# Kernel optimization log

Hardware: AMD Instinct MI355X
Metric: run time of the kernel (lower is better)

Reference implementation:

```python
"""Hybrid bidirectional encoder block: parallel mLSTM + 2-D neighbourhood-attention mixers, gated merge, squared-ReLU MLP.

Inputs : x (BATCH, SEQ, D_MODEL) float32 plus learned parameters (see setup_inputs).
Output : (BATCH, SEQ, D_MODEL), the residual stream after DEPTH layers with the 16 meta tokens dropped.
"""
import jax, jax.numpy as jnp
from jax import lax

D_MODEL = 1024
BATCH = 4
SEQ = 4096
DEPTH = 1

N_META = 16
GRID_W = 64
M_HEADS = 4
M_DV = 256
M_DK = 128
M_INNER = M_HEADS * M_DV
M_CONV = 3
M_CHUNK = 64
NA_HEADS = 8
NA_DH = 64
NA_INNER = NA_HEADS * NA_DH
NA_WIN_H_MAX = 8
NA_WIN_W = 16
NA_SEG_W = NA_WIN_W
NA_REGION_W = 2 * NA_WIN_W
N_BRANCH = 2
D_FF = 4 * D_MODEL
EPS = 1e-6
NEG_LOG_GATE = -1e9
OFF_MX = 0
OFF_MO = OFF_MX + M_INNER
OFF_MG = OFF_MO + M_INNER
OFF_Q = OFF_MG + 4 * M_HEADS
OFF_K = OFF_Q + NA_INNER
OFF_V = OFF_K + NA_INNER
OFF_G = OFF_V + NA_INNER
D_IN_PROJ = OFF_G + N_BRANCH * D_MODEL


def rms_norm(x, g):
    xf = x.astype(jnp.float32)
    y = xf * lax.rsqrt(jnp.mean(jnp.square(xf), axis=-1, keepdims=True) + EPS)
    return (y * g.astype(jnp.float32)).astype(x.dtype)


def centred_depthwise_conv(x, w):
    k = w.shape[0]
    return lax.conv_general_dilated(x, w.astype(x.dtype), (1,), [(k // 2, k // 2)],
                                    dimension_numbers=('NWC', 'WIO', 'NWC'),
                                    feature_group_count=x.shape[-1])


def mlstm_chunkwise(q, k, v, log_i, log_f):
    """Stabilised chunkwise-parallel mLSTM, one direction.
    q, k: [B,H,Lp,dk]; v: [B,H,Lp,dv]; log_i, log_f: [B,H,Lp] (float32). Returns h: [B,H,Lp,dv].
    State (C, n) is stored scaled by exp(-m): true C = exp(m) * C."""
    B, H, Lp, dk = q.shape
    dv = v.shape[-1]
    nc = Lp // M_CHUNK
    chunk = lambda a: jnp.moveaxis(a.reshape(B, H, nc, M_CHUNK, *a.shape[3:]), 2, 0)
    causal = jnp.tril(jnp.ones((M_CHUNK, M_CHUNK), dtype=bool))

    def step(carry, inp):
        C, n, m = carry
        qt, kt, vt, li, lf = inp
        b = jnp.cumsum(lf, axis=-1)
        d = jnp.where(causal, b[..., :, None] - b[..., None, :] + li[..., None, :], -jnp.inf)
        m_inter = b + m[..., None]
        m_t = jnp.maximum(m_inter, jnp.max(d, axis=-1))
        w_inter = jnp.exp(m_inter - m_t)
        s = jnp.einsum('bhtd,bhsd->bhts', qt, kt) * jnp.exp(d - m_t[..., None])
        num = w_inter[..., None] * jnp.einsum('bhtd,bhde->bhte', qt, C) + jnp.einsum('bhts,bhse->bhte', s, vt)
        den = w_inter * jnp.einsum('bhtd,bhd->bht', qt, n) + jnp.sum(s, axis=-1)
        h = num / jnp.maximum(jnp.abs(den), jnp.exp(-m_t))[..., None]
        b_end = b[..., -1]
        a = b_end[..., None] - b + li
        m_new = jnp.maximum(b_end + m, jnp.max(a, axis=-1))
        decay = jnp.exp(b_end + m - m_new)
        kw = kt * jnp.exp(a - m_new[..., None])[..., None]
        C_new = decay[..., None, None] * C + jnp.einsum('bhsd,bhse->bhde', kw, vt)
        n_new = decay[..., None] * n + jnp.sum(kw, axis=2)
        return (C_new, n_new, m_new), h

    init = (jnp.zeros((B, H, dk, dv), jnp.float32), jnp.zeros((B, H, dk), jnp.float32),
            jnp.zeros((B, H), jnp.float32))
    _, hs = lax.scan(step, init, (chunk(q), chunk(k), chunk(v), chunk(log_i), chunk(log_f)))
    return jnp.moveaxis(hs, 0, 2).reshape(B, H, Lp, dv)


def mlstm_bidirectional(q, k, v, gates):
    """q,k: [B,H,L,dk], v: [B,H,L,dv], gates: [B,L,4,H] pre-activations (i_fwd, f_fwd, i_bwd, f_bwd).
    Left-pads so the meta tokens form their own leading chunk; pad slots carry i=0, f=1."""
    n_pad = M_CHUNK - N_META
    pad_t = lambda a: jnp.pad(a, ((0, 0), (0, 0), (n_pad, 0), (0, 0)))
    qp, kp, vp = pad_t(q), pad_t(k), pad_t(v)
    g = jnp.transpose(gates, (0, 2, 3, 1))
    pad_g = lambda a, c: jnp.pad(a, ((0, 0), (0, 0), (n_pad, 0)), constant_values=c)
    li_f = pad_g(g[:, 0], NEG_LOG_GATE)
    lf_f = pad_g(jax.nn.log_sigmoid(g[:, 1]), 0.0)
    li_b = pad_g(g[:, 2], NEG_LOG_GATE)
    lf_b = pad_g(jax.nn.log_sigmoid(g[:, 3]), 0.0)
    h_f = mlstm_chunkwise(qp, kp, vp, li_f, lf_f)
    ft = lambda a: jnp.flip(a, axis=2)
    h_b = ft(mlstm_chunkwise(ft(qp), ft(kp), ft(vp), jnp.flip(li_b, -1), jnp.flip(lf_b, -1)))
    return (h_f + h_b)[:, :, n_pad:]


def neighbourhood_attention(q, k, v, rpb, meta_bias, rows):
    """q,k,v: [B,H,L,dh] (meta tokens first). Real tokens attend to a clamped min(8,ROWS) x 16 grid window
    (gathered per query row-block of 16 columns) plus the 16 meta keys; meta queries attend to meta keys."""
    B, H, _, dh = q.shape
    qm, km, vm = q[:, :, :N_META], k[:, :, :N_META], v[:, :, :N_META]
    qr, kr, vr = q[:, :, N_META:], k[:, :, N_META:], v[:, :, N_META:]
    wh = min(NA_WIN_H_MAX, rows)
    n_seg = GRID_W // NA_SEG_W
    nk = wh * NA_REGION_W
    seg = jnp.arange(n_seg)
    qcols = seg[:, None] * NA_SEG_W + jnp.arange(NA_SEG_W)[None, :]
    reg0 = jnp.clip(seg * NA_SEG_W - NA_WIN_W // 2, 0, GRID_W - NA_REGION_W)
    kcols = reg0[:, None] + jnp.arange(NA_REGION_W)[None, :]
    win0 = jnp.clip(qcols - NA_WIN_W // 2, 0, GRID_W - NA_WIN_W)
    col_ok = (kcols[:, None, :] >= win0[..., None]) & (kcols[:, None, :] < win0[..., None] + NA_WIN_W)
    mask = jnp.broadcast_to(col_ok[:, :, None, :], (n_seg, NA_SEG_W, wh, NA_REGION_W)).reshape(n_seg, NA_SEG_W, nk)
    dc = jnp.clip(kcols[:, None, :] - qcols[..., None], -(NA_WIN_W - 1), NA_WIN_W - 1) + NA_WIN_W - 1
    mb = meta_bias.astype(jnp.float32)

    def row_block(r):
        r0 = jnp.clip(r - wh // 2, 0, rows - wh)
        krows = r0 + jnp.arange(wh)
        dr = krows - r + NA_WIN_H_MAX - 1
        bias = rpb[:, dr[None, None, :, None], dc[:, :, None, :]].reshape(H, n_seg, NA_SEG_W, nk)
        kidx = (krows[None, :, None] * GRID_W + kcols[:, None, :]).reshape(-1)
        qidx = (r * GRID_W + qcols).reshape(-1)
        qb = jnp.take(qr, qidx, axis=2).reshape(B, H, n_seg, NA_SEG_W, dh)
        kb = jnp.take(kr, kidx, axis=2).reshape(B, H, n_seg, nk, dh)
        vb = jnp.take(vr, kidx, axis=2).reshape(B, H, n_seg, nk, dh)
        s_loc = jnp.einsum('bhnqd,bhnkd->bhnqk', qb, kb).astype(jnp.float32) + bias.astype(jnp.float32)
        s_loc = jnp.where(mask, s_loc, -jnp.inf)
        s_met = jnp.einsum('bhnqd,bhmd->bhnqm', qb, km).astype(jnp.float32) + mb[:, None, None, :]
        p = jax.nn.softmax(jnp.concatenate([s_loc, s_met], axis=-1), axis=-1).astype(v.dtype)
        return (jnp.einsum('bhnqk,bhnkd->bhnqd', p[..., :nk], vb)
                + jnp.einsum('bhnqm,bhmd->bhnqd', p[..., nk:], vm))

    o_r = lax.map(row_block, jnp.arange(rows))
    o_r = jnp.moveaxis(o_r, 0, 2).reshape(B, H, rows * GRID_W, dh)
    s_mm = jnp.einsum('bhqd,bhmd->bhqm', qm, km).astype(jnp.float32) + mb[:, None, :]
    o_m = jnp.einsum('bhqm,bhmd->bhqd', jax.nn.softmax(s_mm, axis=-1).astype(v.dtype), vm)
    return jnp.concatenate([o_m, o_r], axis=2)


def setup_inputs(seed: int = 0) -> dict:
    key = jax.random.key(seed)
    ks = jax.random.split(key, 24)
    nrm = lambda kk, shape, scale: jax.random.normal(kk, shape, jnp.float32) * scale
    f_bias = jnp.linspace(3.0, 6.0, M_HEADS, dtype=jnp.float32)
    gate_b = jnp.stack([nrm(ks[6], (M_HEADS,), 0.1),
                        f_bias + nrm(ks[7], (M_HEADS,), 0.1),
                        nrm(ks[8], (M_HEADS,), 0.1),
                        f_bias + nrm(ks[9], (M_HEADS,), 0.1)])
    return {
        'x': nrm(ks[0], (BATCH, SEQ, D_MODEL), 1.0),
        'meta_tokens': nrm(ks[1], (N_META, D_MODEL), 1.0),
        'norm1_g': 1.0 + nrm(ks[2], (D_MODEL,), 0.02),
        'w_in': nrm(ks[3], (D_MODEL, D_IN_PROJ), D_MODEL ** -0.5),
        'mlstm_conv_w': nrm(ks[4], (M_CONV, 1, M_INNER), M_CONV ** -0.5),
        'mlstm_conv_b': nrm(ks[5], (M_INNER,), 0.02),
        'mlstm_wq': nrm(ks[10], (M_HEADS, M_DV, M_DK), M_DV ** -0.5),
        'mlstm_wk': nrm(ks[11], (M_HEADS, M_DV, M_DK), M_DV ** -0.5),
        'mlstm_gate_b': gate_b,
        'mlstm_norm_g': 1.0 + nrm(ks[12], (M_HEADS, M_DV), 0.02),
        'mlstm_skip': 1.0 + nrm(ks[13], (M_INNER,), 0.02),
        'na_q_norm_g': 1.0 + nrm(ks[14], (NA_DH,), 0.02),
        'na_k_norm_g': 1.0 + nrm(ks[15], (NA_DH,), 0.02),
        'na_rpb': nrm(ks[16], (NA_HEADS, 2 * NA_WIN_H_MAX - 1, 2 * NA_WIN_W - 1), 0.02),
        'na_meta_bias': nrm(ks[17], (NA_HEADS, N_META), 0.02),
        'w_branch_a': nrm(ks[18], (M_INNER, D_MODEL), M_INNER ** -0.5),
        'w_branch_b': nrm(ks[19], (NA_INNER, D_MODEL), NA_INNER ** -0.5),
        'w_out': nrm(ks[20], (D_MODEL, D_MODEL), D_MODEL ** -0.5),
        'norm2_g': 1.0 + nrm(ks[21], (D_MODEL,), 0.02),
        'w_ff1': nrm(ks[22], (D_MODEL, D_FF), D_MODEL ** -0.5),
        'w_ff2': nrm(ks[23], (D_FF, D_MODEL), D_FF ** -0.5),
    }


def reference(x, meta_tokens, norm1_g, w_in, mlstm_conv_w, mlstm_conv_b, mlstm_wq, mlstm_wk,
              mlstm_gate_b, mlstm_norm_g, mlstm_skip, na_q_norm_g, na_k_norm_g, na_rpb, na_meta_bias,
              w_branch_a, w_branch_b, w_out, norm2_g, w_ff1, w_ff2):
    B, S, D = x.shape
    rows = S // GRID_W
    L = N_META + S
    h = jnp.concatenate([jnp.broadcast_to(meta_tokens[None].astype(x.dtype), (B, N_META, D)), x], axis=1)
    for _ in range(DEPTH):
        xn = rms_norm(h, norm1_g)
        u = xn @ w_in
        xm = u[..., OFF_MX:OFF_MO]
        xc = jax.nn.silu(centred_depthwise_conv(xm, mlstm_conv_w) + mlstm_conv_b)
        xch = xc.reshape(B, L, M_HEADS, M_DV)
        q_m = jnp.einsum('blhe,hed->bhld', xch, mlstm_wq).astype(jnp.float32)
        k_m = jnp.einsum('blhe,hed->bhld', xch, mlstm_wk).astype(jnp.float32) * (M_DK ** -0.5)
        v_m = xm.reshape(B, L, M_HEADS, M_DV).transpose(0, 2, 1, 3).astype(jnp.float32)
        gates = (u[..., OFF_MG:OFF_Q].reshape(B, L, 4, M_HEADS) + mlstm_gate_b).astype(jnp.float32)
        h_m = mlstm_bidirectional(q_m, k_m, v_m, gates)
        h_m = h_m * lax.rsqrt(jnp.mean(jnp.square(h_m), axis=-1, keepdims=True) + EPS)
        h_m = h_m * mlstm_norm_g.astype(jnp.float32)[None, :, None, :]
        h_m = h_m.transpose(0, 2, 1, 3).reshape(B, L, M_INNER).astype(x.dtype)
        y_a = jax.nn.sigmoid(u[..., OFF_MO:OFF_MG]) * (h_m + mlstm_skip * xc)
        q_n = rms_norm(u[..., OFF_Q:OFF_K].reshape(B, L, NA_HEADS, NA_DH), na_q_norm_g).transpose(0, 2, 1, 3) * (NA_DH ** -0.5)
        k_n = rms_norm(u[..., OFF_K:OFF_V].reshape(B, L, NA_HEADS, NA_DH), na_k_norm_g).transpose(0, 2, 1, 3)
        v_n = u[..., OFF_V:OFF_G].reshape(B, L, NA_HEADS, NA_DH).transpose(0, 2, 1, 3)
        o_n = neighbourhood_attention(q_n, k_n, v_n, na_rpb, na_meta_bias, rows)
        y_b = o_n.transpose(0, 2, 1, 3).reshape(B, L, NA_INNER)
        g_a = jax.nn.sigmoid(u[..., OFF_G:OFF_G + D_MODEL])
        g_b = jax.nn.sigmoid(u[..., OFF_G + D_MODEL:OFF_G + 2 * D_MODEL])
        mix = g_a * (y_a @ w_branch_a) + g_b * (y_b @ w_branch_b)
        h = h + mix @ w_out
        z = rms_norm(h, norm2_g) @ w_ff1
        h = h + jnp.square(jax.nn.relu(z)) @ w_ff2
    return h[:, N_META:]
```

## Files before the change

kernel.hip:

```cpp
#include <hip/hip_runtime.h>
#include <cstdio>
#include <cstdint>

namespace pg8 {
#define PG8_LAS __attribute__((address_space(3)))
typedef unsigned short bf16_t;
typedef short bf16x8 __attribute__((ext_vector_type(8)));
typedef float f32x4 __attribute__((ext_vector_type(4)));
typedef unsigned u32x4 __attribute__((ext_vector_type(4)));
typedef unsigned u32x2 __attribute__((ext_vector_type(2)));
constexpr int BM = 256, BK = 64, HALF = 128, HTB = HALF * BK * 2  , STAGE_BYTES = 8 * HTB, NXCD = 8, WGM = 8;

__host__ __device__ __forceinline__ int lds_byte(int r, int c) { const int st = (r >> 4) * 2 + (c >> 5), rr = r & 15, cc = c & 31, ob = rr * 64 + cc * 2; return st * 1024 + (ob ^ (((ob >> 9) & 1) << 5)); }
__host__ __device__ __forceinline__ void stage_rc(int b, int& R, int& C) { const int st = b / 1024, sb = b % 1024, swz = sb ^ (((sb >> 9) & 1) << 5); R = (st >> 1) * 16 + swz / 64; C = (st & 1) * 32 + (swz % 64) / 2; }
__host__ __device__ __forceinline__ int perm32(int rho) { const int n = rho >> 4, i = rho & 15; return 8 * (i >> 2) + 4 * n + (i & 3); }

struct Unit { int pm, pn; };
struct Gemm { const bf16_t* A; const bf16_t* Bt; int K, lda, ldb, a_pn_cols; const bf16_t* A1; const bf16_t* A2; int plane_tiles; };

struct StaticOrder {
    int nM, nN, nwg, G, c;
    __host__ __device__ void init(int M, int N, int G_, int c_) { nM = M / BM; nN = N / BM; nwg = nM * nN; G = G_; c = c_; }
    __host__ __device__ bool next(int i, Unit& u) const {
        const long L = (long)i * G + c; if (L >= nwg) return false;
        int wgid = (int)L; { const int q = nwg / NXCD, r = nwg % NXCD, xcd = wgid % NXCD, off = wgid / NXCD; wgid = (xcd < r ? xcd * (q + 1) : r * (q + 1) + (xcd - r) * q) + off; }
        const int nig = WGM * nN, gid = wgid / nig, fm = gid * WGM, gsz = (nM - fm) < WGM ? (nM - fm) : WGM;
        u.pm = fm + ((wgid % nig) % gsz); u.pn = (wgid % nig) / gsz; return true;
    }
};

typedef float f32x2_t __attribute__((ext_vector_type(2))); typedef __bf16 bf16x2_t __attribute__((ext_vector_type(2)));
__device__ __forceinline__ unsigned cvt_pk_safe(float lo, float hi) { f32x2_t v = {lo, hi}; bf16x2_t b = __builtin_convertvector(v, bf16x2_t); return __builtin_bit_cast(unsigned, b); }
__device__ __forceinline__ unsigned cvt_pk_bf16(float lo, float hi) { unsigned r; asm volatile("v_cvt_pk_bf16_f32 %0, %1, %2" : "=v"(r) : "v"(lo), "v"(hi)); return r; }

template <class Epi, class Sched, bool ALIGN_EPI = false, bool SP2 = false>
__device__ __forceinline__ void gemm_phase(PG8_LAS unsigned char* lds, const Gemm g, const Sched& S, const Epi& E) {
    const int tid = threadIdx.x, wid = __builtin_amdgcn_readfirstlane(tid >> 6), lane = tid & 63, wr = wid >> 2, wc = wid & 3, fr = lane & 15, fq = lane >> 4;
    const int K = g.K, nt = K / BK;
    unsigned voffA[2], voffB[2];
#pragma unroll
    for (int i = 0; i < 2; ++i) { int R, C; stage_rc(tid * 16 + i * 8192, R, C); const int Rb = Epi::PERM ? ((R & ~31) + perm32(R & 31)) : R;
        voffA[i] = (unsigned)(R * g.lda + C) * 2u; voffB[i] = (unsigned)(Rb * g.ldb + C) * 2u; }
    const size_t kstep = (size_t)(BK * 2);
    const size_t hstepA = (size_t)HALF * g.lda * 2, hstepB = (size_t)HALF * g.ldb * 2;
    const size_t tstepA = 2 * hstepA, tstepB = 2 * hstepB;
    const size_t pnA = (size_t)g.a_pn_cols * 2;
    const unsigned ldsw = (unsigned)wid * 1024u;
    const int aoff = lds_byte(wr * 64 + fr, fq * 8), boff = lds_byte(wc * 32 + fr, fq * 8);
#define PG8_SA(b, h) (((b) * 2 + (h)) * HTB)
#define PG8_SB(b, h) ((4 + (b) * 2 + (h)) * HTB)
#define PG8_STAGE(bufoff, gbase, voff) do { _Pragma("unroll") for (int _i = 0; _i < 2; ++_i) \
        __builtin_amdgcn_global_load_lds((const unsigned*)((const char*)(gbase) + (voff)[_i]), (PG8_LAS unsigned*)(lds + (bufoff) + ldsw + _i * 8192), 16, 0, 0); } while (0)
#define PG8_LDA(dst, b, h) do { _Pragma("unroll") for (int m = 0; m < 4; ++m) _Pragma("unroll") for (int k = 0; k < 2; ++k) dst[m][k] = *(const PG8_LAS bf16x8*)(lds + PG8_SA(b, h) + aoff + m * 2048 + k * 1024); } while (0)
#define PG8_LDB(dst, b, h) do { _Pragma("unroll") for (int n = 0; n < 2; ++n) _Pragma("unroll") for (int k = 0; k < 2; ++k) dst[n][k] = *(const PG8_LAS bf16x8*)(lds + PG8_SB(b, h) + boff + n * 2048 + k * 1024); } while (0)
#define PG8_MMA(ai, bj, At, Bt) do { __builtin_amdgcn_s_setprio(1); _Pragma("unroll") for (int m = 0; m < 4; ++m) _Pragma("unroll") for (int n = 0; n < 2; ++n) _Pragma("unroll") for (int k = 0; k < 2; ++k) \
        acc[ai][bj][m][n] = __builtin_amdgcn_mfma_f32_16x16x32_bf16(Bt[n][k], At[m][k], acc[ai][bj][m][n], 0, 0, 0); __builtin_amdgcn_s_setprio(0); } while (0)
#define PG8_WAIT_V(n) asm volatile("s_waitcnt vmcnt(" #n ")" ::: "memory")
#define PG8_WAIT_L(n) asm volatile("s_waitcnt lgkmcnt(" #n ")" ::: "memory")
#define PG8_BAR __builtin_amdgcn_s_barrier()
#define PG8_SCHED __builtin_amdgcn_sched_barrier(0)
    Unit cur, nxt; int ui = 0;
    if (!S.next(0, cur)) return;
    f32x4 acc[2][2][4][2];
#pragma unroll
    for (int a = 0; a < 2; ++a)
#pragma unroll
        for (int b = 0; b < 2; ++b)
#pragma unroll
            for (int m = 0; m < 4; ++m)
#pragma unroll
                for (int n = 0; n < 2; ++n) acc[a][b][m][n] = (f32x4){0.f, 0.f, 0.f, 0.f};
    bf16x8 At[4][2], B0[2][2], B1[2][2];
    const int pt = g.plane_tiles; const long long pj1 = (const char*)g.A1 - (const char*)g.A - (long long)pt * (long long)kstep, pj2 = (const char*)g.A2 - (const char*)g.A - 2ll * pt * (long long)kstep;
#define PG8_AT(base, t) ((base) + (size_t)(t) * kstep + (((t) >= pt) ? (((t) >= 2 * pt) ? pj2 : pj1) : 0ll))
    const char* cA = (const char*)g.A + (size_t)cur.pm * tstepA + (size_t)cur.pn * pnA; const char* cB = (const char*)g.Bt + (size_t)cur.pn * tstepB;
    if constexpr (SP2) {
        PG8_STAGE(PG8_SB(0, 0), cB, voffB); PG8_STAGE(PG8_SB(0, 1), cB + hstepB, voffB); PG8_STAGE(PG8_SA(0, 0), cA, voffA); PG8_STAGE(PG8_SA(0, 1), cA + hstepA, voffA);
        if (wr == 1) PG8_BAR;
        PG8_WAIT_V(2); PG8_BAR;
        PG8_STAGE(PG8_SB(1, 0), cB + kstep, voffB); PG8_STAGE(PG8_SA(1, 0), cA + kstep, voffA); PG8_STAGE(PG8_SB(1, 1), cB + hstepB + kstep, voffB);
        PG8_WAIT_V(6); PG8_BAR;
    } else {
        PG8_STAGE(PG8_SB(0, 0), cB, voffB); PG8_STAGE(PG8_SA(0, 0), cA, voffA); PG8_STAGE(PG8_SB(0, 1), cB + hstepB, voffB); PG8_STAGE(PG8_SA(0, 1), cA + hstepA, voffA);
        if (wr == 1) PG8_BAR;
        PG8_WAIT_V(4); PG8_BAR;
        PG8_STAGE(PG8_SB(1, 0), cB + kstep, voffB); PG8_STAGE(PG8_SA(1, 0), cA + kstep, voffA); PG8_STAGE(PG8_SB(1, 1), cB + hstepB + kstep, voffB);
        PG8_WAIT_V(6); PG8_BAR;
    }
    for (;;) {
        const bool has_next = S.next(ui + 1, nxt);
        const char* nA = has_next ? (const char*)g.A + (size_t)nxt.pm * tstepA + (size_t)nxt.pn * pnA : cA; const char* nB = has_next ? (const char*)g.Bt + (size_t)nxt.pn * tstepB : cB;
        for (int t = 0; t < nt; t += 2) {
            const bool last = (t == nt - 2);
            if constexpr (Epi::MID_T >= 0) { if (t == Epi::MID_T) E.mid(acc, cur, wr, wc, fr, fq); }
            const char* a1 = PG8_AT(cA, t + 1);
            const char* a2 = last ? nA : PG8_AT(cA, t + 2); const char* b2 = last ? nB : cB + (size_t)(t + 2) * kstep;
            const char* a3 = a2 + kstep; const char* b3 = b2 + kstep;
            if constexpr (SP2) {
            PG8_LDB(B0, 0, 0); PG8_LDB(B1, 0, 1); PG8_SCHED; PG8_LDA(At, 0, 0); PG8_STAGE(PG8_SA(1, 1), a1 + hstepA, voffA);
            PG8_WAIT_V(8); PG8_WAIT_L(0); PG8_BAR; PG8_MMA(0, 0, At, B0); PG8_MMA(0, 1, At, B1); PG8_BAR; PG8_SCHED;
            PG8_LDA(At, 0, 1); PG8_STAGE(PG8_SB(0, 0), b2, voffB); PG8_STAGE(PG8_SB(0, 1), b2 + hstepB, voffB); PG8_STAGE(PG8_SA(0, 0), a2, voffA);
            PG8_WAIT_V(8); PG8_WAIT_L(0); PG8_BAR; PG8_MMA(1, 0, At, B0); PG8_MMA(1, 1, At, B1); PG8_BAR; PG8_SCHED;
            PG8_LDB(B0, 1, 0); PG8_LDB(B1, 1, 1); PG8_SCHED; PG8_LDA(At, 1, 0); PG8_STAGE(PG8_SA(0, 1), a2 + hstepA, voffA);
            PG8_WAIT_V(8); PG8_WAIT_L(0); PG8_BAR; PG8_MMA(0, 0, At, B0); PG8_MMA(0, 1, At, B1); PG8_BAR; PG8_SCHED;
            PG8_LDA(At, 1, 1); PG8_STAGE(PG8_SB(1, 0), b3, voffB); PG8_STAGE(PG8_SB(1, 1), b3 + hstepB, voffB); PG8_STAGE(PG8_SA(1, 0), a3, voffA);
            PG8_WAIT_V(8); PG8_WAIT_L(0); PG8_BAR; PG8_MMA(1, 0, At, B0); PG8_MMA(1, 1, At, B1); PG8_BAR; PG8_SCHED;
            } else {
            PG8_LDB(B0, 0, 0); PG8_SCHED; PG8_LDA(At, 0, 0); PG8_STAGE(PG8_SA(1, 1), a1 + hstepA, voffA);
            PG8_WAIT_L(8); PG8_BAR; PG8_WAIT_L(0); PG8_MMA(0, 0, At, B0); PG8_BAR; PG8_SCHED;
            PG8_LDB(B1, 0, 1); PG8_STAGE(PG8_SB(0, 0), b2, voffB);
            PG8_BAR; PG8_WAIT_L(0); PG8_MMA(0, 1, At, B1); PG8_BAR;
            PG8_LDA(At, 0, 1); PG8_STAGE(PG8_SA(0, 0), a2, voffA);
            PG8_BAR; PG8_WAIT_L(0); PG8_MMA(1, 0, At, B0); PG8_BAR; PG8_SCHED;
            PG8_STAGE(PG8_SB(0, 1), b2 + hstepB, voffB);
            PG8_WAIT_V(6); PG8_BAR; PG8_MMA(1, 1, At, B1); PG8_BAR;
            PG8_LDB(B0, 1, 0); PG8_SCHED; PG8_LDA(At, 1, 0); PG8_STAGE(PG8_SA(0, 1), a2 + hstepA, voffA);
            PG8_WAIT_L(8); PG8_BAR; PG8_WAIT_L(0); PG8_MMA(0, 0, At, B0); PG8_BAR; PG8_SCHED;
            PG8_LDB(B1, 1, 1); PG8_STAGE(PG8_SB(1, 0), b3, voffB);
            PG8_BAR; PG8_WAIT_L(0); PG8_MMA(0, 1, At, B1); PG8_BAR;
            PG8_LDA(At, 1, 1); PG8_STAGE(PG8_SA(1, 0), a3, voffA);
            PG8_BAR; PG8_WAIT_L(0); PG8_MMA(1, 0, At, B0); PG8_BAR; PG8_SCHED;
            PG8_STAGE(PG8_SB(1, 1), b3 + hstepB, voffB);
            PG8_WAIT_V(6); PG8_BAR; PG8_MMA(1, 1, At, B1); PG8_BAR;
            }
        }
        if constexpr (ALIGN_EPI) { if (wr == 0) PG8_BAR; }
        { int t2 = threadIdx.x; asm volatile("" : "+v"(t2)); const int l2 = t2 & 63;
          E(acc, cur, wr, wc, l2 & 15, l2 >> 4); }
        if (!has_next) break;
#pragma unroll
        for (int a = 0; a < 2; ++a)
#pragma unroll
            for (int b = 0; b < 2; ++b)
#pragma unroll
                for (int m = 0; m < 4; ++m)
#pragma unroll
                    for (int n = 0; n < 2; ++n) acc[a][b][m][n] = (f32x4){0.f, 0.f, 0.f, 0.f};
        cur = nxt; cA = nA; cB = nB; ++ui;
        if constexpr (ALIGN_EPI) { if (wr == 1) PG8_BAR; }
    }
    PG8_WAIT_V(0);
    if constexpr (!ALIGN_EPI) { if (wr == 0) PG8_BAR; }
    PG8_BAR;
#undef PG8_AT
#undef PG8_SA
#undef PG8_SB
#undef PG8_STAGE
#undef PG8_LDA
#undef PG8_LDB
#undef PG8_MMA
#undef PG8_WAIT_V
#undef PG8_WAIT_L
#undef PG8_BAR
#undef PG8_SCHED
}
}

constexpr int NWAVES = 8, NTHR = 512;
constexpr int BATCH = 4, SEQ = 4096, DM = 1024, NMETA = 16, LSEQ = SEQ + NMETA;
constexpr int RV = BATCH * LSEQ;
constexpr int RP = 16640;
constexpr int MTOK = BATCH * SEQ;
constexpr int NIN = 5888;
constexpr int MH = 4, MDV = 256, MDK = 128, NAH = 8, NADH = 64, NAI = 512, DFF = 4096;
constexpr int NCHUNK = 65;
constexpr float EPS = 1e-6f;

constexpr size_t MiB = 1u << 20, QMiB = 1u << 18;
constexpr size_t WS_CTL = 0, CTL_ZERO_BYTES = 128 * 1024;
constexpr size_t WS_WIN = 3 * MiB;
constexpr size_t WS_WQK = 58 * QMiB;
constexpr size_t WS_WA = 15 * MiB;
constexpr size_t WS_WB = 17 * MiB;
constexpr size_t WS_WOUT = 18 * MiB;
constexpr size_t WS_RA = 20 * MiB;
constexpr size_t WS_VR = WS_RA, WS_WFF1 = WS_RA, WS_WFF2 = WS_RA + 8 * MiB;
constexpr size_t WS_SFRAG = 3 * MiB;
constexpr size_t WS_RB = 145 * QMiB;
constexpr size_t WS_XM = WS_RB, WS_H2B = WS_RB;
constexpr size_t WS_RC = 275 * QMiB;
constexpr size_t WS_SO = WS_RC, WS_MIX = WS_RC;
constexpr size_t WS_QN = 405 * QMiB;
constexpr size_t WS_KN = 470 * QMiB;
constexpr size_t WS_YB = 535 * QMiB;
constexpr size_t WS_FAC = WS_YB;
constexpr size_t WS_YA = 730 * QMiB;
constexpr size_t WS_RG = 150 * MiB;
constexpr size_t WS_XN = WS_RG, WS_XC = WS_RG, WS_HF = WS_RG;
constexpr size_t WS_QKM = 730 * QMiB;
constexpr size_t WS_HB = 215 * MiB;
constexpr size_t WS_GATES = 247 * MiB;
constexpr size_t WS_SCAL = 994 * QMiB;
constexpr size_t WS_ROWSS = 1002 * QMiB;
constexpr size_t WS_HID = WS_QN;
constexpr size_t WS_END = 256 * MiB;
constexpr size_t SCAL_ARR = (size_t)32 * NCHUNK * 64;
static_assert(WS_SFRAG + (size_t)32 * 64 * 6 * 1024 <= WS_WA && WS_GATES + (size_t)RP * 16 * 4 <= WS_SCAL && WS_SCAL + 3 * SCAL_ARR * 4 <= WS_ROWSS && WS_ROWSS + (size_t)MTOK * 16 * 4 <= WS_END, "small buffers");
static_assert(WS_YB + (size_t)MTOK * 512 * 2 <= WS_RG && WS_HID + (size_t)MTOK * DFF * 2 <= WS_GATES && WS_H2B + (size_t)MTOK * DM * 2 <= WS_RC, "ws map");
constexpr int CW_BAR = 4096;

constexpr int RING_BYTES = 131072;
constexpr int LDSCTL_OFF = 146944, MISC_OFF = LDSCTL_OFF + 320;
constexpr int LDS_BYTES = 147456;

#define GAS __attribute__((address_space(1)))
#define LAS __attribute__((address_space(3)))
typedef unsigned short bf16;
typedef unsigned v4u __attribute__((ext_vector_type(4)));
typedef unsigned v2u __attribute__((ext_vector_type(2)));
typedef float f32x4 __attribute__((ext_vector_type(4)));
typedef short bf16x8 __attribute__((ext_vector_type(8)));
typedef short s16x4 __attribute__((ext_vector_type(4)));
typedef GAS unsigned gu32;
#define RLX_AGENT __ATOMIC_RELAXED, __HIP_MEMORY_SCOPE_AGENT
#define LDS_WAIT() asm volatile("s_waitcnt lgkmcnt(0)" ::: "memory")
__device__ __forceinline__ unsigned f2bf(float f) { unsigned u = __builtin_bit_cast(unsigned, f); return (u + 0x7fffu + ((u >> 16) & 1u)) >> 16; }
__device__ __forceinline__ unsigned pk2(float lo, float hi) { return f2bf(lo) | (f2bf(hi) << 16); }
__device__ __forceinline__ float bflo(unsigned u) { return __builtin_bit_cast(float, u << 16); }
__device__ __forceinline__ float bfhi(unsigned u) { return __builtin_bit_cast(float, u & 0xffff0000u); }
__device__ __forceinline__ float bf1(unsigned short u) { return __builtin_bit_cast(float, (unsigned)u << 16); }
__device__ __forceinline__ float sigmoidf_(float x) { return __builtin_amdgcn_rcpf(1.0f + __expf(-x)); }

#define XB_TMO      128
#define XB_XCNT(j)  (256  + 64 * (j))
#define XB_XSUB(j)  (1280 + 64 * (j))
#define XB_XGEN(j)  (2304 + 64 * (j))
#define XB_TOP      3328
#define XB_TOPGEN   3392
#define XCD_BAR_WORDS 3456
#define XB_SPIN_CAP (1u << 22)

__device__ __forceinline__ unsigned xb_ld(unsigned* p)              { return __hip_atomic_load(p, __ATOMIC_RELAXED, __HIP_MEMORY_SCOPE_AGENT); }
__device__ __forceinline__ unsigned xb_add(unsigned* p, unsigned v) { return __hip_atomic_fetch_add(p, v, __ATOMIC_RELAXED, __HIP_MEMORY_SCOPE_AGENT); }
__device__ __forceinline__ unsigned xb_xcc_id() { return (unsigned)__builtin_amdgcn_s_getreg((3 << 11) | 20) & 0xFu; }
#define XB_SPIN(cond, bar) do { unsigned _sp = 0; while (cond) { __builtin_amdgcn_s_sleep(1); \
    if ((++_sp & 255u) == 0u) { if (xb_ld(&(bar)[XB_TMO])) break; if (_sp > XB_SPIN_CAP) { atomicAdd(&(bar)[XB_TMO], 1u); break; } } } } while (0)

struct XcdBarrier { unsigned* bar; unsigned x; volatile LAS unsigned* st; };

__device__ __forceinline__ XcdBarrier xcd_barrier_post(unsigned* bar, volatile LAS unsigned* st) {
    XcdBarrier b; b.bar = bar; b.x = xb_xcc_id(); b.st = st;
    if (threadIdx.x == 0) (void)xb_add(&bar[XB_XCNT(b.x)], 1u);
    return b;
}
__device__ __forceinline__ void xcd_barrier_complete(unsigned* bar, unsigned x, unsigned& nloc, unsigned& nx) {
    const unsigned G = gridDim.x * gridDim.y * gridDim.z;
    unsigned sum, cnt, mine, sp = 0u;
    for (;;) {
        sum = 0u; cnt = 0u; mine = 0u;
#pragma unroll
        for (unsigned j = 0; j < 16; ++j) { const unsigned c = xb_ld(&bar[XB_XCNT(j)]); sum += c; cnt += (c > 0u) ? 1u : 0u; mine = (j == x) ? c : mine; }
        if (sum == G) break;
        __builtin_amdgcn_s_sleep(1);
        if ((++sp & 255u) == 0u) { if (xb_ld(&bar[XB_TMO])) break; if (sp > XB_SPIN_CAP) { atomicAdd(&bar[XB_TMO], 1u); break; } }
    }
    nloc = mine > 0u ? mine : 1u; nx = cnt > 0u ? cnt : 1u;
}
__device__ __forceinline__ void xcd_barrier(const XcdBarrier& b) {
    asm volatile("s_waitcnt vmcnt(0)" ::: "memory");
    __syncthreads();
    if (threadIdx.x == 0) {
        unsigned* bar = b.bar;
        __builtin_amdgcn_s_waitcnt(0);
        unsigned nloc = b.st[0], nx = b.st[1];
        if (nloc == 0u) { xcd_barrier_complete(bar, b.x, nloc, nx); b.st[0] = nloc; b.st[1] = nx; }
        const unsigned old = xb_add(&bar[XB_XSUB(b.x)], 1u);
        const unsigned gen = old / nloc;
        if (old + 1u == (gen + 1u) * nloc) {
            __builtin_amdgcn_fence(__ATOMIC_RELEASE, "agent");
            asm volatile("s_waitcnt vmcnt(0)" ::: "memory");
            const unsigned og = xb_add(&bar[XB_TOP], 1u);
            const unsigned tg = og / nx;
            if (og + 1u == (tg + 1u) * nx) xb_add(&bar[XB_TOPGEN], 1u);
            else XB_SPIN(xb_ld(&bar[XB_TOPGEN]) == tg, bar);
            __builtin_amdgcn_fence(__ATOMIC_ACQUIRE, "agent");
            xb_add(&bar[XB_XGEN(b.x)], 1u);
            asm volatile("s_waitcnt vmcnt(0)" ::: "memory");
        } else {
            XB_SPIN(xb_ld(&bar[XB_XGEN(b.x)]) == gen, bar);
            __builtin_amdgcn_fence(__ATOMIC_ACQUIRE, "agent");
            asm volatile("s_waitcnt vmcnt(0)" ::: "memory");
        }
    }
    __syncthreads();
}

__device__ __forceinline__ void sb_arrive(const XcdBarrier& b, unsigned* w) {
    asm volatile("s_waitcnt vmcnt(0)" ::: "memory");
    __syncthreads();
    if (threadIdx.x == 0) {
        __builtin_amdgcn_s_waitcnt(0);
        unsigned nloc = b.st[0], nx = b.st[1];
        if (nloc == 0u) { xcd_barrier_complete(b.bar, b.x, nloc, nx); b.st[0] = nloc; b.st[1] = nx; }
        const unsigned old = xb_add(&w[64 * b.x], 1u);
        if (old + 1u == nloc) {
            __builtin_amdgcn_fence(__ATOMIC_RELEASE, "agent");
            asm volatile("s_waitcnt vmcnt(0)" ::: "memory");
            xb_add(&w[1024], 1u);
        }
    }
}
__device__ __forceinline__ void sb_wait_lane0(const XcdBarrier& b, unsigned* w) {
    const unsigned nx = b.st[1];
    XB_SPIN(xb_ld(&w[1024]) < nx, b.bar);
    __builtin_amdgcn_fence(__ATOMIC_ACQUIRE, "agent");
    asm volatile("s_waitcnt vmcnt(0)" ::: "memory");
}

__device__ __forceinline__ float wave_sum(float v) {
#pragma unroll
    for (int o = 1; o < 64; o <<= 1) v += __shfl_xor(v, o);
    return v;
}

struct Ptrs {
    const float *x, *meta, *norm1_g, *w_in, *conv_w, *conv_b, *wq, *wk, *gate_b, *mnorm_g, *mskip, *qn_g, *kn_g, *rpb, *mbias, *w_a, *w_b, *w_out, *norm2_g, *w_ff1, *w_ff2;
    float* out; unsigned char* ws;
};
#define WSP(T, off) ((T*)(p.ws + (off)))

constexpr int SCR_STRIDE = 18368;
__device__ __forceinline__ void p0_tr64(const float* W, int ldw, int srccol0, int nvalid, bf16* WT, int pitch, int drow0, int k0, int kdst0, const float* kscale, float scale, LAS float* scr, int lane, int hi_skip = 0) {
    (void)scr;
    const int n4 = lane & 15, kq = lane >> 4; if (n4 >= 8) srccol0 += hi_skip;
    f32x4 v[2][8];
#pragma unroll
    for (int hk = 0; hk < 2; ++hk)
#pragma unroll
        for (int j = 0; j < 8; ++j) { v[hk][j] = (f32x4){0.f, 0.f, 0.f, 0.f}; if (4 * n4 < nvalid) v[hk][j] = *(const GAS f32x4*)(W + (size_t)(k0 + 32 * hk + 8 * kq + j) * ldw + srccol0 + 4 * n4); }
#pragma unroll
    for (int hk = 0; hk < 2; ++hk) { float s[8];
#pragma unroll
        for (int j = 0; j < 8; ++j) { s[j] = scale; if (kscale) s[j] *= kscale[k0 + 32 * hk + 8 * kq + j]; }
#pragma unroll
        for (int e = 0; e < 4; ++e) { v4u o; o.x = pk2(v[hk][0][e] * s[0], v[hk][1][e] * s[1]); o.y = pk2(v[hk][2][e] * s[2], v[hk][3][e] * s[3]); o.z = pk2(v[hk][4][e] * s[4], v[hk][5][e] * s[5]); o.w = pk2(v[hk][6][e] * s[6], v[hk][7][e] * s[7]);
            *(GAS v4u*)(WT + (size_t)(drow0 + 4 * n4 + e) * pitch + kdst0 + k0 + 32 * hk + 8 * kq) = o; } }
}
__device__ __forceinline__ void p0_plain(const float* W, int K, int N, bf16* WT, int pitch, int kdst0, const float* kscale, float scale, LAS float* scr, int item, int lane) {
    const int nblk = N / 64, kb = item / nblk, nb = item % nblk;
    p0_tr64(W, N, 64 * nb, 64, WT, pitch, 64 * nb, 64 * kb, kdst0, kscale, scale, scr, lane);
}
template <int PART>
__device__ __forceinline__ void p0_prologue(const Ptrs& p, LAS unsigned char* lds, int gw, int NGW, int wave, int lane) {
    LAS float* scr = (LAS float*)(lds + wave * SCR_STRIDE);
    constexpr int I_IN = 16 * (NIN / 64), I_QK = 4 * 2 * 4 * 2, I_A = 16 * 16, I_B = 8 * 16, I_O = 16 * 16;
    constexpr int NITEMS = I_IN + I_QK + I_A + I_B + I_O;
    for (int it = (PART == 0 ? gw : I_IN + I_QK + gw); it < (PART == 0 ? I_IN + I_QK : NITEMS); it += NGW) {
        int r = it;
        if (r < I_IN) { const int nblk = NIN / 64, kb = r / nblk, nb = r % nblk, n0 = 64 * nb;
            int src, nv;
            int hs = 0;
            if (n0 < 2048) { src = n0; nv = 64; }
            else if (n0 < 3072) { const int t = (n0 - 2048) >> 8, w = (n0 - 2048) & 255, bj = w >> 7, hl = (w & 127) >> 5;
                src = (t < 2 ? 2064 : 2576) + (4 * (t & 1) + hl) * 64 + 32 * bj; nv = 64; hs = 32; }
            else if (n0 < 3584) { src = n0 + 16; nv = 64; }
            else if (n0 < 5632) { const int k = (n0 - 3584) >> 8, w = (n0 - 3584) & 255; src = (w < 128 ? 3600 : 4624 - 128) + 128 * k + w; nv = 64; }
            else if (n0 == 5632) { src = 2048; nv = 16; } else { src = 0; nv = 0; }
            p0_tr64(p.w_in, 5648, src, nv, WSP(bf16, WS_WIN), 1024, n0, 64 * kb, 0, nullptr, 1.f, scr, lane, hs); continue; } r -= I_IN;
        if (r < I_QK) { const int h = r >> 4, qk = (r >> 3) & 1, sub = r & 7, kb = sub >> 1, nb = sub & 1;
            const float* W = (qk ? p.wk : p.wq) + (size_t)h * 256 * 128;
            p0_tr64(W, 128, 64 * nb, 64, WSP(bf16, WS_WQK) + (size_t)h * 256 * 256, 256, qk * 128 + 64 * nb, 64 * kb, 0, nullptr, qk ? 0.08838834764831845f : 1.f, scr, lane); continue; } r -= I_QK;
        if (r < I_A) { p0_plain(p.w_a, 1024, 1024, WSP(bf16, WS_WA), 1536, 0, nullptr, 1.f, scr, r, lane); continue; } r -= I_A;
        if (r < I_B) { p0_plain(p.w_b, 512, 1024, WSP(bf16, WS_WA), 1536, 1024, nullptr, 1.f, scr, r, lane); continue; } r -= I_B;
        p0_plain(p.w_out, 1024, 1024, WSP(bf16, WS_WOUT), 1024, 0, nullptr, 1.f, scr, r, lane);
    }
    if constexpr (PART == 1) return;
    bf16* XN = WSP(bf16, WS_XN);
    const GAS f32x4* g1 = (const GAS f32x4*)p.norm1_g + lane;
    for (int row0 = 2 * (NGW - 1 - gw); row0 < RP; row0 += 2 * NGW) {
        f32x4 v[2][4]; float s[2] = {0.f, 0.f};
#pragma unroll
        for (int q = 0; q < 2; ++q) { const int row = row0 + q;
            if (row < RV) { const int b = row / LSEQ, l = row - b * LSEQ;
                const float* src = (l < NMETA) ? p.meta + (size_t)l * DM : p.x + ((size_t)b * SEQ + (l - NMETA)) * DM;
                const GAS f32x4* xr = (const GAS f32x4*)src + lane;
#pragma unroll
                for (int j = 0; j < 4; ++j) v[q][j] = xr[64 * j]; }
            else {
#pragma unroll
                for (int j = 0; j < 4; ++j) v[q][j] = (f32x4){0.f, 0.f, 0.f, 0.f}; } }
#pragma unroll
        for (int q = 0; q < 2; ++q)
#pragma unroll
            for (int j = 0; j < 4; ++j) s[q] += (v[q][j].x * v[q][j].x + v[q][j].y * v[q][j].y) + (v[q][j].z * v[q][j].z + v[q][j].w * v[q][j].w);
#pragma unroll
        for (int q = 0; q < 2; ++q) { const float rs = 1.0f / sqrtf(wave_sum(s[q]) * (1.f / DM) + EPS);
            GAS unsigned long long* o8 = (GAS unsigned long long*)(XN + (size_t)(row0 + q) * DM) + lane;
#pragma unroll
            for (int j = 0; j < 4; ++j) { const f32x4 g = g1[64 * j]; o8[64 * j] = (unsigned long long)pk2(v[q][j].x * rs * g.x, v[q][j].y * rs * g.y) | ((unsigned long long)pk2(v[q][j].z * rs * g.z, v[q][j].w * rs * g.w) << 32); } }
    }
}
template <int PART>
__device__ __forceinline__ void p_ffw(const Ptrs& p, LAS unsigned char* lds, int gw, int NGW, int wave, int lane) {
    constexpr int I_1 = 16 * 64, I_2 = 64 * 16;
    for (int it = gw; it < (PART == 0 ? I_1 : I_2); it += NGW) {
        if constexpr (PART == 0) p0_plain(p.w_ff1, 1024, 4096, WSP(bf16, WS_WFF1), 1024, 0, p.norm2_g, 1.f, nullptr, it, lane);
        else p0_plain(p.w_ff2, 4096, 1024, WSP(bf16, WS_WFF2), 4096, 0, nullptr, 1.f, nullptr, it, lane);
    }
}

struct EpiIn {
    static constexpr bool PERM = true; static constexpr int MID_T = -1;
    unsigned char* ws; float* out; const float* qng; const float* kng;
    __device__ __forceinline__ void operator()(const pg8::f32x4 (&acc)[2][2][4][2], const pg8::Unit& u, int wr, int wc, int fr, int fq) const {
        using namespace pg8;
        const int row0 = u.pm * BM + wr * 64 + fr, pn = u.pn;
        const int cl = wc * 32 + 8 * fq;
        if (pn == 22) {
            if (wc == 0 && fq < 2) { float* G = (float*)(ws + WS_GATES);
#pragma unroll
                for (int ai = 0; ai < 2; ++ai)
#pragma unroll
                    for (int m = 0; m < 4; ++m) { float* rp = G + (size_t)(row0 + ai * HALF + m * 16) * 16 + 8 * fq;
                        *(f32x4*)rp = acc[ai][0][m][0]; *(f32x4*)(rp + 4) = acc[ai][0][m][1]; } }
            return; }
        if (pn >= 8 && pn < 12) {
            const bool isk = pn >= 10; const int head = 4 * (pn & 1) + wc; bf16_t* base = (bf16_t*)(ws + (isk ? WS_KN : WS_QN)) + head * 64 + 8 * fq;
            const float* gp = (isk ? kng : qng) + 8 * fq; float gn[2][8];
#pragma unroll
            for (int bj = 0; bj < 2; ++bj)
#pragma unroll
                for (int e = 0; e < 8; ++e) gn[bj][e] = gp[32 * bj + e] * (isk ? 1.0f : 0.125f * 1.4426950408889634f);
#pragma unroll
            for (int ai = 0; ai < 2; ++ai)
#pragma unroll
                for (int m = 0; m < 4; ++m) { const int row = row0 + ai * HALF + m * 16; float ss = 0.f;
#pragma unroll
                    for (int bj = 0; bj < 2; ++bj)
#pragma unroll
                        for (int n = 0; n < 2; ++n) { const f32x4 v = acc[ai][bj][m][n]; ss += (v[0] * v[0] + v[1] * v[1]) + (v[2] * v[2] + v[3] * v[3]); }
                    ss += __shfl_xor(ss, 16); ss += __shfl_xor(ss, 32);
                    const float rs = 1.0f / sqrtf(ss * (1.f / 64.f) + EPS);
#pragma unroll
                    for (int bj = 0; bj < 2; ++bj) { const f32x4 v0 = acc[ai][bj][m][0] * rs, v1 = acc[ai][bj][m][1] * rs;
                        u32x4 w; w.x = cvt_pk_bf16(v0[0] * gn[bj][0], v0[1] * gn[bj][1]); w.y = cvt_pk_bf16(v0[2] * gn[bj][2], v0[3] * gn[bj][3]); w.z = cvt_pk_bf16(v1[0] * gn[bj][4], v1[1] * gn[bj][5]); w.w = cvt_pk_bf16(v1[2] * gn[bj][6], v1[3] * gn[bj][7]);
                        *(u32x4*)(base + (size_t)row * 512 + 32 * bj) = w; } }
            return; }
        bf16_t* base; int ldc, col; bool sig = false, tok = false;
        if (pn < 4) { base = (bf16_t*)(ws + WS_XM); ldc = 1024; col = pn * 256; }
        else if (pn < 8) { base = (bf16_t*)(ws + WS_SO); ldc = 1024; col = (pn - 4) * 256; sig = true; }
        else if (pn < 14) { base = (bf16_t*)(ws + WS_VR); ldc = 512; col = (pn - 12) * 256; }
        else {
            bf16_t* GR = (bf16_t*)out; bf16_t* GB = (bf16_t*)out + (size_t)MTOK * 1024; const int gcol = (pn - 14) * 128 + cl;
#pragma unroll
            for (int ai = 0; ai < 2; ++ai)
#pragma unroll
                for (int m = 0; m < 4; ++m) {
                    int row = row0 + ai * HALF + m * 16; const int b = row / LSEQ, l = row - b * LSEQ; if (row >= RV || l < NMETA) continue; row = b * SEQ + l - NMETA;
                    float gr[8], gb[8];
#pragma unroll
                    for (int n = 0; n < 2; ++n)
#pragma unroll
                        for (int e = 0; e < 4; ++e) { const float ea = __expf(-acc[ai][0][m][n][e]), eb2 = __expf(-acc[ai][1][m][n][e]); const float sb = __builtin_amdgcn_rcpf(1.0f + eb2);
                            gb[4 * n + e] = sb; gr[4 * n + e] = (1.0f + eb2) * __builtin_amdgcn_rcpf(1.0f + ea); }
                    u32x4 w; w.x = cvt_pk_bf16(gr[0], gr[1]); w.y = cvt_pk_bf16(gr[2], gr[3]); w.z = cvt_pk_bf16(gr[4], gr[5]); w.w = cvt_pk_bf16(gr[6], gr[7]);
                    *(u32x4*)(GR + (size_t)row * 1024 + gcol) = w;
                    w.x = cvt_pk_bf16(gb[0], gb[1]); w.y = cvt_pk_bf16(gb[2], gb[3]); w.z = cvt_pk_bf16(gb[4], gb[5]); w.w = cvt_pk_bf16(gb[6], gb[7]);
                    *(u32x4*)(GB + (size_t)row * 1024 + gcol) = w; }
            return; }
#pragma unroll
        for (int ai = 0; ai < 2; ++ai)
#pragma unroll
            for (int m = 0; m < 4; ++m) {
                int row = row0 + ai * HALF + m * 16; bool ok = true;
                if (tok) { const int b = row / LSEQ, l = row - b * LSEQ; ok = (row < RV) && (l >= NMETA); row = b * SEQ + l - NMETA; }
                if (!ok) continue;
                bf16_t* rowp = base + (size_t)row * ldc + col + cl;
#pragma unroll
                for (int bj = 0; bj < 2; ++bj) { f32x4 v0 = acc[ai][bj][m][0], v1 = acc[ai][bj][m][1];
                    if (sig) {
#pragma unroll
                        for (int e = 0; e < 4; ++e) { v0[e] = sigmoidf_(v0[e]); v1[e] = sigmoidf_(v1[e]); } }
                    u32x4 w; w.x = cvt_pk_bf16(v0[0], v0[1]); w.y = cvt_pk_bf16(v0[2], v0[3]); w.z = cvt_pk_bf16(v1[0], v1[1]); w.w = cvt_pk_bf16(v1[2], v1[3]);
                    *(u32x4*)(rowp + bj * HALF) = w; } }
    }
};

__device__ __forceinline__ void conv_silu16(const bf16* XM, int b, int l, int lane, const float (&cw)[3][16], const float (&cb)[16], float (&o)[16]) {
    const bf16* r1 = XM + ((size_t)b * LSEQ + l) * DM + 16 * lane;
    v4u a0[2] = {{0, 0, 0, 0}, {0, 0, 0, 0}}, a1[2], a2[2] = {{0, 0, 0, 0}, {0, 0, 0, 0}};
    a1[0] = *(const GAS v4u*)r1; a1[1] = *(const GAS v4u*)(r1 + 8);
    if (l > 0) { a0[0] = *(const GAS v4u*)(r1 - DM); a0[1] = *(const GAS v4u*)(r1 - DM + 8); }
    if (l < LSEQ - 1) { a2[0] = *(const GAS v4u*)(r1 + DM); a2[1] = *(const GAS v4u*)(r1 + DM + 8); }
#pragma unroll
    for (int q = 0; q < 2; ++q)
#pragma unroll
        for (int e = 0; e < 4; ++e) {
            const int c = q * 8 + e * 2;
            const float y0 = cb[c] + cw[0][c] * bflo(a0[q][e]) + cw[1][c] * bflo(a1[q][e]) + cw[2][c] * bflo(a2[q][e]);
            const float y1 = cb[c + 1] + cw[0][c + 1] * bfhi(a0[q][e]) + cw[1][c + 1] * bfhi(a1[q][e]) + cw[2][c + 1] * bfhi(a2[q][e]);
            o[c] = y0 * sigmoidf_(y0); o[c + 1] = y1 * sigmoidf_(y1); }
}
__device__ __forceinline__ void load_conv_w(const Ptrs& p, int lane, float (&cw)[3][16], float (&cb)[16]) {
#pragma unroll
    for (int j = 0; j < 3; ++j)
#pragma unroll
        for (int q = 0; q < 4; ++q) { const f32x4 v = *(const GAS f32x4*)(p.conv_w + (size_t)j * DM + 16 * lane + 4 * q); cw[j][4 * q] = v.x; cw[j][4 * q + 1] = v.y; cw[j][4 * q + 2] = v.z; cw[j][4 * q + 3] = v.w; }
#pragma unroll
    for (int q = 0; q < 4; ++q) { const f32x4 v = *(const GAS f32x4*)(p.conv_b + 16 * lane + 4 * q); cb[4 * q] = v.x; cb[4 * q + 1] = v.y; cb[4 * q + 2] = v.z; cb[4 * q + 3] = v.w; }
}
__device__ __forceinline__ v4u conv_silu8_raw(const v4u a0, const v4u a1, const v4u a2, const float (&cw)[3][8], const float (&cb)[8]) {
    v4u o;
#pragma unroll
    for (int e = 0; e < 4; ++e) { const int c = 2 * e;
        const float y0 = cb[c] + cw[0][c] * bflo(a0[e]) + cw[1][c] * bflo(a1[e]) + cw[2][c] * bflo(a2[e]);
        const float y1 = cb[c + 1] + cw[0][c + 1] * bfhi(a0[e]) + cw[1][c + 1] * bfhi(a1[e]) + cw[2][c + 1] * bfhi(a2[e]);
        o[e] = pk2(y0 * sigmoidf_(y0), y1 * sigmoidf_(y1)); }
    return o;
}
__device__ __forceinline__ v4u conv_silu8(const bf16* XM, int b, int l, int col0, const float (&cw)[3][8], const float (&cb)[8]) {
    const bf16* r1 = XM + ((size_t)b * LSEQ + l) * DM + col0;
    v4u a0 = {0, 0, 0, 0}, a2 = {0, 0, 0, 0}; const v4u a1 = *(const GAS v4u*)r1;
    if (l > 0) a0 = *(const GAS v4u*)(r1 - DM);
    if (l < LSEQ - 1) a2 = *(const GAS v4u*)(r1 + DM);
    return conv_silu8_raw(a0, a1, a2, cw, cb);
}
__device__ __forceinline__ void load_conv_w8(const Ptrs& p, int col0, float (&cw)[3][8], float (&cb)[8]) {
#pragma unroll
    for (int j = 0; j < 3; ++j)
#pragma unroll
        for (int q = 0; q < 2; ++q) { const f32x4 v = *(const GAS f32x4*)(p.conv_w + (size_t)j * DM + col0 + 4 * q); cw[j][4 * q] = v.x; cw[j][4 * q + 1] = v.y; cw[j][4 * q + 2] = v.z; cw[j][4 * q + 3] = v.w; }
#pragma unroll
    for (int q = 0; q < 2; ++q) { const f32x4 v = *(const GAS f32x4*)(p.conv_b + col0 + 4 * q); cb[4 * q] = v.x; cb[4 * q + 1] = v.y; cb[4 * q + 2] = v.z; cb[4 * q + 3] = v.w; }
}
__device__ __forceinline__ void gate_scalars(const Ptrs& p, int gw, int NGW, int lane) {
    const float* GT = WSP(float, WS_GATES); float* SB = WSP(float, WS_SCAL); float* SG = SB + SCAL_ARR; float* SPM = SG + SCAL_ARR;
    for (int it = gw; it < 32 * NCHUNK; it += NGW) {
        const int seq = it / NCHUNK, c = it - seq * NCHUNK, dir = seq & 1, h = (seq >> 1) & 3, b = seq >> 3;
        const int l = dir ? (LSEQ - 1 - 64 * c - lane) : (64 * c + lane - 48);
        float li = -1e9f, lf = 0.f;
        if (l >= 0) { const float* gr = GT + ((size_t)b * LSEQ + l) * 16 + dir * 8 + h;
            li = gr[0] + p.gate_b[(dir * 2) * 4 + h];
            const float f = gr[4] + p.gate_b[(dir * 2 + 1) * 4 + h];
            lf = -(fmaxf(-f, 0.f) + log1pf(expf(-fabsf(f)))); }
        float bs = lf;
#pragma unroll
        for (int o = 1; o < 64; o <<= 1) { const float t = __shfl_up(bs, o); if (lane >= o) bs += t; }
        const float gg = li - bs; float pm = gg;
#pragma unroll
        for (int o = 1; o < 64; o <<= 1) { const float t = __shfl_up(pm, o); if (lane >= o) pm = fmaxf(pm, t); }
        const size_t idx = (size_t)it * 64 + lane; SB[idx] = bs; SG[idx] = gg; SPM[idx] = pm;
    }
}
__device__ __forceinline__ void p3_head(const Ptrs& p, LAS unsigned char* lds, int pm, int h, int vcu, int gw, int NGW, int wave, int lane) {
    const bf16* XM = WSP(bf16, WS_XM); bf16* XC = WSP(bf16, WS_XC);
    const int col0 = h * 256 + 8 * (lane & 31);
    const bool extra = vcu < 16;
    const int rt = vcu & 3, hh = (vcu >> 2) & 3, c16 = lane & 15, g = lane >> 4;
    bf16x8 bfr[2][8];
    { float cw[3][8], cb[8]; load_conv_w8(p, col0, cw, cb);
      const int rbase = 256 * pm + 32 * wave + 16 * (lane >> 5);
      v4u rw[18];
#pragma unroll
      for (int i = 0; i < 18; ++i) { const int row = rbase + i - 1, b = (row < 0 ? 0 : row) / LSEQ, l = row - b * LSEQ; rw[i] = (v4u){0, 0, 0, 0};
          if (row >= 0 && row < RV) rw[i] = *(const GAS v4u*)(XM + (size_t)row * DM + col0); (void)l; }
      v4u xa0 = {0, 0, 0, 0}, xa1 = {0, 0, 0, 0}, xa2 = {0, 0, 0, 0};
      const int xrow = MTOK + 16 * rt + 2 * wave + (lane >> 5), xb = xrow / LSEQ, xl = xrow - xb * LSEQ, colx = hh * 256 + 8 * (lane & 31);
      if (extra) { const bf16* r1 = XM + (size_t)xrow * DM + colx; xa1 = *(const GAS v4u*)r1; if (xl > 0) xa0 = *(const GAS v4u*)(r1 - DM); if (xl < LSEQ - 1) xa2 = *(const GAS v4u*)(r1 + DM);
#pragma unroll
          for (int t2 = 0; t2 < 2; ++t2) { const bf16* bp = WSP(bf16, WS_WQK) + (size_t)(hh * 256 + 16 * (2 * wave + t2) + c16) * 256 + 8 * g;
#pragma unroll
              for (int ks = 0; ks < 8; ++ks) bfr[t2][ks] = *(const GAS bf16x8*)(bp + 32 * ks); } }
#pragma unroll
      for (int i = 0; i < 16; ++i) { const int row = rbase + i, b = row / LSEQ, l = row - b * LSEQ;
          const v4u a0 = (l > 0) ? rw[i] : (v4u){0, 0, 0, 0}, a1 = rw[i + 1], a2 = (l < LSEQ - 1) ? rw[i + 2] : (v4u){0, 0, 0, 0};
          v4u o;
#pragma unroll
          for (int e = 0; e < 4; ++e) { const int cc = 2 * e;
              const float y0 = cb[cc] + cw[0][cc] * bflo(a0[e]) + cw[1][cc] * bflo(a1[e]) + cw[2][cc] * bflo(a2[e]);
              const float y1 = cb[cc + 1] + cw[0][cc + 1] * bfhi(a0[e]) + cw[1][cc + 1] * bfhi(a1[e]) + cw[2][cc + 1] * bfhi(a2[e]);
              o[e] = pk2(y0 * sigmoidf_(y0), y1 * sigmoidf_(y1)); }
          *(GAS v4u*)(XC + (size_t)row * DM + col0) = o; }
      if (extra) { float cwx[3][8], cbx[8]; load_conv_w8(p, colx, cwx, cbx);
          *(LAS v4u*)(lds + (2 * wave + (lane >> 5)) * 528 + 16 * (lane & 31)) = conv_silu8_raw(xa0, xa1, xa2, cwx, cbx); } }
    gate_scalars(p, gw, NGW, lane);
    if (extra) {
        __syncthreads();
        bf16x8 af[8];
#pragma unroll
        for (int ks = 0; ks < 8; ++ks) af[ks] = *(const LAS bf16x8*)(lds + c16 * 528 + (32 * ks + 8 * g) * 2);
#pragma unroll
        for (int t2 = 0; t2 < 2; ++t2) { const int nt = 2 * wave + t2;
            f32x4 acc = (f32x4){0.f, 0.f, 0.f, 0.f};
#pragma unroll
            for (int ks = 0; ks < 8; ++ks) acc = __builtin_amdgcn_mfma_f32_16x16x32_bf16(bfr[t2][ks], af[ks], acc, 0, 0, 0);
            v2u o; o.x = pg8::cvt_pk_safe(acc[0], acc[1]); o.y = pg8::cvt_pk_safe(acc[2], acc[3]);
            *(GAS v2u*)(WSP(bf16, WS_QKM) + (size_t)(MTOK + 16 * rt + c16) * 1024 + hh * 256 + 16 * nt + 4 * g) = o; }
    }
    asm volatile("s_waitcnt vmcnt(0)" ::: "memory"); __syncthreads();
}

struct EpiStoreBf16 {
    static constexpr bool PERM = true; static constexpr int MID_T = -1;
    bf16* O; int ldc;
    __device__ __forceinline__ void operator()(const pg8::f32x4 (&acc)[2][2][4][2], const pg8::Unit& u, int wr, int wc, int fr, int fq) const {
        using namespace pg8;
        const int row0 = u.pm * BM + wr * 64 + fr, col0 = u.pn * BM + wc * 32 + 8 * fq;
#pragma unroll
        for (int ai = 0; ai < 2; ++ai)
#pragma unroll
            for (int m = 0; m < 4; ++m) { bf16* rowp = O + (size_t)(row0 + ai * HALF + m * 16) * ldc + col0;
#pragma unroll
                for (int bj = 0; bj < 2; ++bj) { const f32x4 v0 = acc[ai][bj][m][0], v1 = acc[ai][bj][m][1];
                    u32x4 w; w.x = cvt_pk_bf16(v0[0], v0[1]); w.y = cvt_pk_bf16(v0[2], v0[3]); w.z = cvt_pk_bf16(v1[0], v1[1]); w.w = cvt_pk_bf16(v1[2], v1[3]);
                    *(u32x4*)(rowp + bj * HALF) = w; } }
    }
};
struct EpiMix {
    static constexpr bool PERM = true; static constexpr int MID_T = 16;
    bf16* MIX; const bf16* GA; const bf16* GB;
    __device__ __forceinline__ void mid(pg8::f32x4 (&acc)[2][2][4][2], const pg8::Unit& u, int wr, int wc, int fr, int fq) const {
        using namespace pg8;
        int row0 = u.pm * BM + wr * 64 + fr; const int col0 = u.pn * BM + wc * 32 + 8 * fq;
        asm volatile("" : "+v"(row0));
#pragma unroll
        for (int ai = 0; ai < 2; ++ai)
#pragma unroll
            for (int m2 = 0; m2 < 2; ++m2) { u32x4 a[2][2];
#pragma unroll
                for (int mm = 0; mm < 2; ++mm)
#pragma unroll
                    for (int bj = 0; bj < 2; ++bj) a[mm][bj] = *(const u32x4*)(GA + (size_t)(row0 + ai * HALF + (2 * m2 + mm) * 16) * 1024 + col0 + bj * HALF);
#pragma unroll
                for (int mm = 0; mm < 2; ++mm)
#pragma unroll
                    for (int bj = 0; bj < 2; ++bj) { const u32x4 g4 = a[mm][bj]; f32x4& v0 = acc[ai][bj][2 * m2 + mm][0]; f32x4& v1 = acc[ai][bj][2 * m2 + mm][1];
                        v0[0] *= bflo(g4.x); v0[1] *= bfhi(g4.x); v0[2] *= bflo(g4.y); v0[3] *= bfhi(g4.y); v1[0] *= bflo(g4.z); v1[1] *= bfhi(g4.z); v1[2] *= bflo(g4.w); v1[3] *= bfhi(g4.w); }
                asm volatile("" ::: "memory"); }
    }
    __device__ __forceinline__ void operator()(const pg8::f32x4 (&acc)[2][2][4][2], const pg8::Unit& u, int wr, int wc, int fr, int fq) const {
        using namespace pg8;
        const int row0 = u.pm * BM + wr * 64 + fr, col0 = u.pn * BM + wc * 32 + 8 * fq;
#pragma unroll
        for (int ai = 0; ai < 2; ++ai)
#pragma unroll
            for (int m = 0; m < 4; ++m) { const size_t off = (size_t)(row0 + ai * HALF + m * 16) * 1024 + col0;
#pragma unroll
                for (int bj = 0; bj < 2; ++bj) { const f32x4 v0 = acc[ai][bj][m][0], v1 = acc[ai][bj][m][1];
                    const u32x4 gv = *(const u32x4*)(GB + off + bj * HALF);
                    u32x4 w; w.x = cvt_pk_bf16(v0[0] * bflo(gv.x), v0[1] * bfhi(gv.x)); w.y = cvt_pk_bf16(v0[2] * bflo(gv.y), v0[3] * bfhi(gv.y)); w.z = cvt_pk_bf16(v1[0] * bflo(gv.z), v1[1] * bfhi(gv.z)); w.w = cvt_pk_bf16(v1[2] * bflo(gv.w), v1[3] * bfhi(gv.w));
                    *(u32x4*)(MIX + off + bj * HALF) = w; } }
    }
};
struct EpiOut {
    static constexpr bool PERM = false; static constexpr int MID_T = -1;
    const float* X; float* OUT; bf16* H2B; float* ROWSS;
    __device__ __forceinline__ void operator()(const pg8::f32x4 (&acc)[2][2][4][2], const pg8::Unit& u, int wr, int wc, int fr, int fq) const {
        using namespace pg8;
        const int row0 = u.pm * BM + wr * 64 + fr, col0 = u.pn * BM + wc * 32 + 4 * fq;
#pragma unroll
        for (int ai = 0; ai < 2; ++ai)
#pragma unroll
            for (int m = 0; m < 4; ++m) { const int row = row0 + ai * HALF + m * 16; const size_t off = (size_t)row * 1024 + col0; float ss = 0.f;
#pragma unroll
                for (int bj = 0; bj < 2; ++bj)
#pragma unroll
                    for (int n = 0; n < 2; ++n) { const size_t o2 = off + bj * HALF + n * 16; const f32x4 xv = *(const f32x4*)(X + o2); const f32x4 hv = xv + acc[ai][bj][m][n];
                        ss += (hv[0] * hv[0] + hv[1] * hv[1]) + (hv[2] * hv[2] + hv[3] * hv[3]);
                        u32x2 w; w.x = cvt_pk_bf16(hv[0], hv[1]); w.y = cvt_pk_bf16(hv[2], hv[3]); *(u32x2*)(H2B + o2) = w; }
                ss += __shfl_xor(ss, 16); ss += __shfl_xor(ss, 32);
                if (fq == 0) ROWSS[(size_t)row * 16 + u.pn * 4 + wc] = ss; }
    }
};
struct EpiFF1 {
    static constexpr bool PERM = true; static constexpr int MID_T = -1;
    bf16* HID; const float* ROWSS;
    __device__ __forceinline__ void operator()(const pg8::f32x4 (&acc)[2][2][4][2], const pg8::Unit& u, int wr, int wc, int fr, int fq) const {
        using namespace pg8;
        const int row0 = u.pm * BM + wr * 64 + fr, col0 = u.pn * BM + wc * 32 + 8 * fq;
#pragma unroll
        for (int ai = 0; ai < 2; ++ai)
#pragma unroll
            for (int m = 0; m < 4; ++m) { const int row = row0 + ai * HALF + m * 16;
                const f32x4* rp = (const f32x4*)(ROWSS + (size_t)row * 16); const f32x4 a = rp[0], b = rp[1], c = rp[2], d = rp[3];
                const float tot = ((a[0] + a[1]) + (a[2] + a[3])) + ((b[0] + b[1]) + (b[2] + b[3])) + ((c[0] + c[1]) + (c[2] + c[3])) + ((d[0] + d[1]) + (d[2] + d[3]));
                const float rs = 1.0f / sqrtf(tot * (1.f / 1024.f) + EPS);
                bf16* rowp = HID + (size_t)row * DFF + col0;
#pragma unroll
                for (int bj = 0; bj < 2; ++bj) { f32x4 v0 = acc[ai][bj][m][0] * rs, v1 = acc[ai][bj][m][1] * rs;
#pragma unroll
                    for (int e = 0; e < 4; ++e) { const float z0 = fmaxf(v0[e], 0.f), z1 = fmaxf(v1[e], 0.f); v0[e] = z0 * z0; v1[e] = z1 * z1; }
                    u32x4 w; w.x = cvt_pk_bf16(v0[0], v0[1]); w.y = cvt_pk_bf16(v0[2], v0[3]); w.z = cvt_pk_bf16(v1[0], v1[1]); w.w = cvt_pk_bf16(v1[2], v1[3]);
                    *(u32x4*)(rowp + bj * HALF) = w; } }
    }
};
struct EpiFF2 {
    static constexpr bool PERM = false; static constexpr int MID_T = -1;
    float* OUT; const bf16* H2B;
    __device__ __forceinline__ void operator()(const pg8::f32x4 (&acc)[2][2][4][2], const pg8::Unit& u, int wr, int wc, int fr, int fq) const {
        using namespace pg8;
        const int row0 = u.pm * BM + wr * 64 + fr, col0 = u.pn * BM + wc * 32 + 4 * fq;
#pragma unroll
        for (int ai = 0; ai < 2; ++ai)
#pragma unroll
            for (int m = 0; m < 4; ++m) { const size_t off = (size_t)(row0 + ai * HALF + m * 16) * 1024 + col0;
#pragma unroll
                for (int bj = 0; bj < 2; ++bj)
#pragma unroll
                    for (int n = 0; n < 2; ++n) { const size_t o2 = off + bj * HALF + n * 16; const u32x2 hb = *(const u32x2*)(H2B + o2);
                        *(f32x4*)(OUT + o2) = (f32x4){bflo(hb.x), bfhi(hb.x), bflo(hb.y), bfhi(hb.y)} + acc[ai][bj][m][n]; } }
    }
};

__device__ __forceinline__ s16x4 ds_tr16(const LAS unsigned char* a) { return __builtin_bit_cast(s16x4, __builtin_amdgcn_ds_read_tr16_b64_v4i16((LAS s16x4*)a)); }
__device__ __forceinline__ bf16x8 cat8(s16x4 lo, s16x4 hi) { return (bf16x8){lo[0], lo[1], lo[2], lo[3], hi[0], hi[1], hi[2], hi[3]}; }
__device__ __forceinline__ bf16x8 pack8(const float* f) { v4u w; w.x = pg8::cvt_pk_safe(f[0], f[1]); w.y = pg8::cvt_pk_safe(f[2], f[3]); w.z = pg8::cvt_pk_safe(f[4], f[5]); w.w = pg8::cvt_pk_safe(f[6], f[7]); return __builtin_bit_cast(bf16x8, w); }
constexpr int SC_QP = 272, SC_VP = 80;
constexpr int SC_Q = 0, SC_K = 64 * SC_QP, SC_V = 2 * 64 * SC_QP, SC_S = SC_V + 64 * SC_VP, SC_SF = SC_S + 1280, SC_STAGE = SC_SF + 6144;
constexpr int SC_CIMG = 2 * SC_STAGE;
constexpr int SC_NIMG = SC_CIMG + 16384;
constexpr int SC_MC = SC_NIMG + 8192;
constexpr int SC_FL = SC_MC + 544;
static_assert(SC_FL + 4096 <= LDSCTL_OFF && SC_STAGE % 16 == 0, "scan LDS");
#define SF_BASE(tb) ((tb) == 0 ? 0 : (tb) == 1 ? 1 : (tb) == 2 ? 2 : 4)
#define SCHED_FENCE() __builtin_amdgcn_sched_barrier(0)
constexpr int FACW = 320;

__device__ __forceinline__ void scan_setup(const Ptrs& p, LAS unsigned char* lds, int item, int wid, int lane) {
    const int seq = item >> 3;
    const float* SB = WSP(float, WS_SCAL) + (size_t)seq * NCHUNK * 64; const float* SPM = SB + 2 * SCAL_ARR;
    if (wid == 0) {
        const float b63a = SB[(size_t)lane * 64 + 63], p63a = SPM[(size_t)lane * 64 + 63], b63b = SB[(size_t)64 * 64 + 63], p63b = SPM[(size_t)64 * 64 + 63];
        float m = 0.f;
        for (int c = 0; c < 65; ++c) {
            const int cl = c & 63;
            const float bb = (c < 64) ? __builtin_bit_cast(float, __builtin_amdgcn_readlane(__builtin_bit_cast(int, b63a), cl)) : b63b, pp = (c < 64) ? __builtin_bit_cast(float, __builtin_amdgcn_readlane(__builtin_bit_cast(int, p63a), cl)) : p63b;
            const float M63 = fmaxf(m, pp);
            if (lane == 0) { ((LAS float*)(lds + SC_MC))[c] = m; ((LAS float*)(lds + SC_MC))[68 + c] = M63; }
            m = bb + M63; }
    }
    __syncthreads();
}
__device__ __forceinline__ void scan_prepass(const Ptrs& p, LAS unsigned char* lds, int item, int wid, int lane) {
    using pg8::f32x4;
    const int seq = item >> 3, sl = item & 7, dir = seq & 1, h = (seq >> 1) & 3, b = seq >> 3, c16 = lane & 15, g = lane >> 4;
    const int c = 8 * wid + sl, nsteps = dir ? 64 : 65;
    const bool active = c < nsteps && !(dir == 0 && c == 0);
    for (int cc = c; cc < nsteps; cc += 64) {
        if (!(cc < nsteps) || (dir == 0 && cc == 0)) continue;
        const float* SG = WSP(float, WS_SCAL) + SCAL_ARR + (size_t)seq * NCHUNK * 64;
        LAS float* Fl = (LAS float*)(lds + SC_FL + wid * 512);
        { const float* SBq = WSP(float, WS_SCAL) + (size_t)seq * NCHUNK * 64; const float* SPMq = SBq + 2 * SCAL_ARR;
          const float mc = ((const LAS float*)(lds + SC_MC))[cc], M63 = ((const LAS float*)(lds + SC_MC))[68 + cc];
          const float Mt = fmaxf(mc, SPMq[(size_t)cc * 64 + lane]);
          const float Fv = __expf(SG[(size_t)cc * 64 + lane] - M63), Rv = __expf(fminf(M63 - Mt, 80.f));
          Fl[lane] = Fv; Fl[64 + lane] = Rv;
          float* FAC = WSP(float, WS_FAC) + (size_t)(seq * 64 + (dir ? cc : cc - 1)) * FACW;
          FAC[lane] = Fv; FAC[64 + lane] = Rv; FAC[128 + lane] = __expf(mc - Mt); FAC[192 + lane] = __expf(-(SBq[(size_t)cc * 64 + lane] + Mt)); }
        LDS_WAIT(); asm volatile("" ::: "memory");
        const bf16* QKM = WSP(bf16, WS_QKM);
        auto rowp = [&](int t) -> const bf16* { const int l = dir ? (LSEQ - 1 - 64 * cc - t) : (64 * cc + t - 48); return QKM + ((size_t)b * LSEQ + l) * 1024 + h * 256 + 8 * g; };
        v4u* SF = (v4u*)(p.ws + WS_SFRAG) + ((size_t)(seq * 64 + (dir ? cc : cc - 1)) * 6) * 64 + lane;
        bf16x8 qa[4][4], ka[4][4];
#pragma unroll
        for (int tb = 0; tb < 4; ++tb) { const bf16* qp = rowp(16 * tb + c16);
#pragma unroll
            for (int ks = 0; ks < 4; ++ks) { qa[tb][ks] = *(const GAS bf16x8*)(qp + 32 * ks); ka[tb][ks] = *(const GAS bf16x8*)(qp + 128 + 32 * ks); } }
#pragma unroll
        for (int tb = 0; tb < 4; ++tb) {
            f32x4 X[4]; float rsum = 0.f;
#pragma unroll
            for (int sb = 0; sb <= tb; ++sb) {
                f32x4 x = (f32x4){0.f, 0.f, 0.f, 0.f};
#pragma unroll
                for (int ks = 0; ks < 4; ++ks) x = __builtin_amdgcn_mfma_f32_16x16x32_bf16(ka[sb][ks], qa[tb][ks], x, 0, 0, 0);
                const f32x4 F4 = *(const LAS f32x4*)(Fl + 16 * sb + 4 * g);
#pragma unroll
                for (int r = 0; r < 4; ++r) { float v = x[r]; if (sb == tb) v = (4 * g + r <= c16) ? v : 0.f; x[r] = v; rsum += v * F4[r]; }
                X[sb] = x; }
            rsum += __shfl_xor(rsum, 16); rsum += __shfl_xor(rsum, 32);
            if (g == 0) { float* FAC = WSP(float, WS_FAC) + (size_t)(seq * 64 + (dir ? cc : cc - 1)) * FACW; FAC[256 + 16 * tb + c16] = Fl[64 + 16 * tb + c16] * rsum; }
#pragma unroll
            for (int k2 = 0; 2 * k2 <= tb; ++k2) { float sf[8];
#pragma unroll
                for (int j = 0; j < 4; ++j) { sf[j] = X[2 * k2][j]; sf[4 + j] = (2 * k2 + 1 <= tb) ? X[(2 * k2 + 1 <= tb) ? 2 * k2 + 1 : 0][j] : 0.f; }
                SF[(SF_BASE(tb) + k2) * 64] = __builtin_bit_cast(v4u, pack8(sf)); }
        }
        LDS_WAIT(); asm volatile("" ::: "memory");
    }
    (void)active;
}
__device__ __forceinline__ void scan_B(const Ptrs& p, LAS unsigned char* lds, int item, int tid, int wid, int lane) {
    using pg8::f32x4;
    const int seq = item >> 3, sl = item & 7, dir = seq & 1, h = (seq >> 1) & 3, b = seq >> 3;
    const int nsteps = dir ? 64 : 65;
    const int c16 = lane & 15, g = lane >> 4;
    const float* SB = WSP(float, WS_SCAL) + (size_t)seq * NCHUNK * 64; const float* SG = SB + SCAL_ARR; const float* SPM = SG + SCAL_ARR;
    const int qrow0 = (tid >> 4) & 15, qc = tid & 15;
    const int vrow = (tid >> 2) & 63, vpc = tid & 3;
    const int farr = (tid >> 6) & 3, ft = tid & 63;
    const long long rstep = dir ? -64 : 64;
    auto row_l = [&](int c, int t) -> int { return dir ? (LSEQ - 1 - 64 * c - t) : (64 * c + t - 48); };
    const bf16* qkp; const bf16* vp;
    { const bf16* QKM = WSP(bf16, WS_QKM); const bf16* XM = WSP(bf16, WS_XM);
      qkp = QKM + ((size_t)b * LSEQ + row_l(1, qrow0)) * 1024 + h * 256 + 8 * qc;
      vp = XM + ((size_t)b * LSEQ + row_l(1, vrow)) * 1024 + h * 256 + 32 * sl + 8 * vpc; }
    const long long r16 = dir ? -16 * 1024 : 16 * 1024;
    v4u rq[4], rk[4], rv, rs0, rs1 = {0, 0, 0, 0}; float rx1 = 0.f, rx2 = 0.f, rfv = 0.f;
    const float* facb = WSP(float, WS_FAC) + ((size_t)seq * 64 - (dir ? 0 : 1)) * FACW;
    const v4u* sfp = (const v4u*)(p.ws + WS_SFRAG) + ((size_t)seq * 64 - (dir ? 0 : 1)) * 384 + tid;
    auto issue = [&](int c) {
        const long long off = (long long)(c - 1) * rstep * 1024;
#pragma unroll
        for (int i = 0; i < 4; ++i) { rq[i] = *(const GAS v4u*)(qkp + off + i * r16); rk[i] = *(const GAS v4u*)(qkp + off + i * r16 + 128); }
        rv = *(const GAS v4u*)(vp + off);
        rx1 = facb[(size_t)c * FACW + tid]; rfv = facb[(size_t)c * FACW + vrow]; if (tid >= 128 && tid < 192) rx2 = facb[(size_t)c * FACW + 128 + tid];
        rs0 = *(const GAS v4u*)(sfp + (size_t)c * 384); if (tid < 128) rs1 = *(const GAS v4u*)(sfp + (size_t)c * 384 + 256);
    };
    auto commit = [&](int c, int stage) {
        LAS unsigned char* S = lds + stage * SC_STAGE;
#pragma unroll
        for (int i = 0; i < 4; ++i) { const int t = qrow0 + 16 * i; *(LAS v4u*)(S + SC_Q + t * SC_QP + 16 * qc) = rq[i]; *(LAS v4u*)(S + SC_K + t * SC_QP + 16 * qc) = rk[i]; }
        { v4u fv;
          fv.x = pg8::cvt_pk_safe(bflo(rv.x) * rfv, bfhi(rv.x) * rfv); fv.y = pg8::cvt_pk_safe(bflo(rv.y) * rfv, bfhi(rv.y) * rfv); fv.z = pg8::cvt_pk_safe(bflo(rv.z) * rfv, bfhi(rv.z) * rfv); fv.w = pg8::cvt_pk_safe(bflo(rv.w) * rfv, bfhi(rv.w) * rfv);
          *(LAS v4u*)(S + SC_V + vrow * SC_VP + 16 * vpc) = fv; }
        *(LAS v4u*)(S + SC_SF + tid * 16) = rs0; if (tid < 128) *(LAS v4u*)(S + SC_SF + (256 + tid) * 16) = rs1;
        *(LAS float*)(S + SC_S + tid * 4) = rx1; if (tid >= 128 && tid < 192) *(LAS float*)(S + SC_S + (128 + tid) * 4) = rx2;
    };
    { const bf16* QKM = WSP(bf16, WS_QKM); const bf16* XM = WSP(bf16, WS_XM);
#pragma unroll
      for (int i = 0; i < 4; ++i) { const int l = row_l(0, qrow0 + 16 * i); rq[i] = (v4u){0, 0, 0, 0}; rk[i] = (v4u){0, 0, 0, 0};
          if (l >= 0) { const bf16* src = QKM + ((size_t)b * LSEQ + l) * 1024 + h * 256 + 8 * qc; rq[i] = *(const GAS v4u*)src; rk[i] = *(const GAS v4u*)(src + 128); } }
      rv = (v4u){0, 0, 0, 0};
      { const int l = row_l(0, vrow); if (l >= 0) rv = *(const GAS v4u*)(XM + ((size_t)b * LSEQ + l) * 1024 + h * 256 + 32 * sl + 8 * vpc); }
      { const float x1 = (farr == 0 ? SG : SPM)[ft], x2 = (farr == 3) ? SB[ft] : 0.f;
        const float mc = ((const LAS float*)(lds + SC_MC))[0], M63 = ((const LAS float*)(lds + SC_MC))[68], Mt = fmaxf(mc, x1);
        if (farr == 0) rx1 = __expf(x1 - M63); else if (farr == 1) rx1 = __expf(fminf(M63 - Mt, 80.f)); else if (farr == 2) rx1 = __expf(mc - Mt); else rx1 = __expf(-(x2 + Mt));
        rfv = __expf(SG[vrow] - M63);
        if (dir && tid >= 128 && tid < 192) rx2 = facb[128 + tid]; }
      rs0 = (v4u){0, 0, 0, 0}; if (dir) { rs0 = *(const GAS v4u*)sfp; if (tid < 128) rs1 = *(const GAS v4u*)(sfp + 256); }
      commit(0, 0); }
    __syncthreads();
    f32x4 Cs[2][2], Ns[2];
#pragma unroll
    for (int i = 0; i < 2; ++i) { Ns[i] = (f32x4){0.f, 0.f, 0.f, 0.f}; Cs[0][i] = Ns[i]; Cs[1][i] = Ns[i]; }
    const int ktr_off = (8 * g + (c16 >> 2)) * SC_QP + 8 * (c16 & 3) + 32 * (2 * wid);
    const int vtr_off = ((c16 >> 2)) * SC_VP + 8 * (c16 & 3);
    for (int c = 0; c < nsteps; ++c) {
        const int st = c & 1;
        if (c + 1 < nsteps) issue(c + 1);
        const LAS unsigned char* S = lds + st * SC_STAGE;
        const LAS unsigned char* Ks = S + SC_K; const LAS unsigned char* Vs = S + SC_V;
        const LAS float* fF = (const LAS float*)(S + SC_S); const LAS float* fW = fF + 128;
        f32x4 gf[2][2]; s16x4 bvlo[2][2], bvhi[2][2], klo[2][2], khi[2][2];
#pragma unroll
        for (int ks = 0; ks < 2; ++ks) { gf[ks][0] = *(const LAS f32x4*)(fF + 32 * ks + 8 * g); gf[ks][1] = *(const LAS f32x4*)(fF + 32 * ks + 8 * g + 4); }
#pragma unroll
        for (int eb = 0; eb < 2; ++eb)
#pragma unroll
            for (int ks = 0; ks < 2; ++ks) { const LAS unsigned char* va = Vs + vtr_off + 32 * eb + (32 * ks + 8 * g) * SC_VP; bvlo[eb][ks] = ds_tr16(va); bvhi[eb][ks] = ds_tr16(va + 4 * SC_VP); }
#pragma unroll
        for (int d2 = 0; d2 < 2; ++d2)
#pragma unroll
            for (int ks = 0; ks < 2; ++ks) { const LAS unsigned char* ka = Ks + ktr_off + 32 * ks * SC_QP + 32 * d2; klo[d2][ks] = ds_tr16(ka); khi[d2][ks] = ds_tr16(ka + 4 * SC_QP); }
        const float decay = fW[63];
        SCHED_FENCE();
        bf16x8 Bf[2][2], Fb[2];
#pragma unroll
        for (int ks = 0; ks < 2; ++ks) { float ff[8];
#pragma unroll
            for (int j = 0; j < 4; ++j) { ff[j] = gf[ks][0][j]; ff[4 + j] = gf[ks][1][j]; }
            Fb[ks] = pack8(ff);
#pragma unroll
            for (int eb = 0; eb < 2; ++eb) Bf[eb][ks] = cat8(bvlo[eb][ks], bvhi[eb][ks]); }
#pragma unroll
        for (int d2 = 0; d2 < 2; ++d2) { Cs[0][d2] *= decay; Cs[1][d2] *= decay; Ns[d2] *= decay; }
#pragma unroll
        for (int ks = 0; ks < 2; ++ks)
#pragma unroll
            for (int d2 = 0; d2 < 2; ++d2) { const bf16x8 A = cat8(klo[d2][ks], khi[d2][ks]);
                Cs[0][d2] = __builtin_amdgcn_mfma_f32_16x16x32_bf16(A, Bf[0][ks], Cs[0][d2], 0, 0, 0);
                Cs[1][d2] = __builtin_amdgcn_mfma_f32_16x16x32_bf16(A, Bf[1][ks], Cs[1][d2], 0, 0, 0);
                Ns[d2] = __builtin_amdgcn_mfma_f32_16x16x32_bf16(A, Fb[ks], Ns[d2], 0, 0, 0); }
#pragma unroll
        for (int eb = 0; eb < 2; ++eb) { const float cfv[8] = {Cs[eb][0][0], Cs[eb][0][1], Cs[eb][0][2], Cs[eb][0][3], Cs[eb][1][0], Cs[eb][1][1], Cs[eb][1][2], Cs[eb][1][3]};
            *(LAS bf16x8*)(lds + SC_CIMG + (st ^ 1) * 8192 + (eb * 4 + wid) * 1024 + lane * 16) = pack8(cfv); }
        { const float nfv[8] = {Ns[0][0], Ns[0][1], Ns[0][2], Ns[0][3], Ns[1][0], Ns[1][1], Ns[1][2], Ns[1][3]};
          *(LAS bf16x8*)(lds + SC_NIMG + (st ^ 1) * 4096 + wid * 1024 + lane * 16) = pack8(nfv); }
        if (c + 1 < nsteps) commit(c + 1, st ^ 1);
        asm volatile("s_waitcnt lgkmcnt(0)" ::: "memory"); __builtin_amdgcn_s_barrier(); asm volatile("" ::: "memory");
    }
}
template <int TB>
__device__ __forceinline__ void scan_A(const Ptrs& p, LAS unsigned char* lds, int item, int lane) {
    using pg8::f32x4;
    const int seq = item >> 3, sl = item & 7, dir = seq & 1, h = (seq >> 1) & 3, b = seq >> 3;
    const int nsteps = dir ? 64 : 65;
    const int c16 = lane & 15, g = lane >> 4;
    auto row_l = [&](int c, int t) -> int { return dir ? (LSEQ - 1 - 64 * c - t) : (64 * c + t - 48); };
    __syncthreads();
    const int qrow_off = (16 * TB + c16) * SC_QP;
    const int vtr_off = ((c16 >> 2)) * SC_VP + 8 * (c16 & 3);
    bf16* hop = (dir ? WSP(bf16, WS_HB) : WSP(bf16, WS_HF)) + ((size_t)b * SEQ + (row_l(1, 16 * TB + c16) - NMETA)) * 1024 + h * 256 + 32 * sl + 4 * g;
    const long long rstep = dir ? -64 : 64;
    constexpr int NK2 = (TB >= 2) ? 2 : 1;
    for (int c = 0; c < nsteps; ++c) {
        const int st = c & 1;
        const LAS unsigned char* S = lds + st * SC_STAGE;
        const LAS unsigned char* Qs = S + SC_Q; const LAS unsigned char* Vs = S + SC_V;
        const LAS float* fF = (const LAS float*)(S + SC_S); const LAS float* fR = fF + 64; const LAS float* fW = fF + 128; const LAS float* fE = fF + 192; const LAS float* fQ = fF + 256;
        bf16x8 cf[2][4], nf[4], sfr[NK2]; v2u qlo[4], qhi[4]; s16x4 svlo[2][NK2], svhi[2][NK2];
#pragma unroll
        for (int kk = 0; kk < 4; ++kk) { cf[0][kk] = *(const LAS bf16x8*)(lds + SC_CIMG + st * 8192 + kk * 1024 + lane * 16); cf[1][kk] = *(const LAS bf16x8*)(lds + SC_CIMG + st * 8192 + (4 + kk) * 1024 + lane * 16);
            nf[kk] = *(const LAS bf16x8*)(lds + SC_NIMG + st * 4096 + kk * 1024 + lane * 16); }
#pragma unroll
        for (int kk = 0; kk < 4; ++kk) { qlo[kk] = *(const LAS v2u*)(Qs + qrow_off + 64 * kk + 8 * g); qhi[kk] = *(const LAS v2u*)(Qs + qrow_off + 64 * kk + 32 + 8 * g); }
#pragma unroll
        for (int k2 = 0; k2 < NK2; ++k2) sfr[k2] = *(const LAS bf16x8*)(S + SC_SF + (SF_BASE(TB) + k2) * 1024 + lane * 16);
#pragma unroll
        for (int eb = 0; eb < 2; ++eb)
#pragma unroll
            for (int k2 = 0; k2 < NK2; ++k2) { const LAS unsigned char* va = Vs + vtr_off + 32 * eb + (32 * k2 + 4 * g) * SC_VP; svlo[eb][k2] = ds_tr16(va); svhi[eb][k2] = ds_tr16(va + 16 * SC_VP); }
        const float Rt = fR[16 * TB + c16], Wt = fW[16 * TB + c16], Et = fE[16 * TB + c16], Qt = fQ[16 * TB + c16];
        SCHED_FENCE();
        f32x4 P0 = (f32x4){0.f, 0.f, 0.f, 0.f}, P1 = P0, Pn = P0, Sv0 = P0, Sv1 = P0;
#pragma unroll
        for (int kk = 0; kk < 4; ++kk) { const bf16x8 A = __builtin_bit_cast(bf16x8, (v4u){qlo[kk].x, qlo[kk].y, qhi[kk].x, qhi[kk].y});
            P0 = __builtin_amdgcn_mfma_f32_16x16x32_bf16(cf[0][kk], A, P0, 0, 0, 0); P1 = __builtin_amdgcn_mfma_f32_16x16x32_bf16(cf[1][kk], A, P1, 0, 0, 0);
            Pn = __builtin_amdgcn_mfma_f32_16x16x32_bf16(nf[kk], A, Pn, 0, 0, 0); }
#pragma unroll
        for (int k2 = 0; k2 < NK2; ++k2) {
            Sv0 = __builtin_amdgcn_mfma_f32_16x16x32_bf16(cat8(svlo[0][k2], svhi[0][k2]), sfr[k2], Sv0, 0, 0, 0);
            Sv1 = __builtin_amdgcn_mfma_f32_16x16x32_bf16(cat8(svlo[1][k2], svhi[1][k2]), sfr[k2], Sv1, 0, 0, 0); }
        if (!(dir == 0 && c == 0)) {
            bf16* op = hop + (long long)(c - 1) * rstep * 1024;
            const float den = Wt * Pn[0] + Qt, inv = __builtin_amdgcn_rcpf(fmaxf(fabsf(den), Et)), wi = Wt * inv, ri = Rt * inv;
            v2u o0, o1;
            o0.x = pg8::cvt_pk_safe(wi * P0[0] + ri * Sv0[0], wi * P0[1] + ri * Sv0[1]); o0.y = pg8::cvt_pk_safe(wi * P0[2] + ri * Sv0[2], wi * P0[3] + ri * Sv0[3]);
            o1.x = pg8::cvt_pk_safe(wi * P1[0] + ri * Sv1[0], wi * P1[1] + ri * Sv1[1]); o1.y = pg8::cvt_pk_safe(wi * P1[2] + ri * Sv1[2], wi * P1[3] + ri * Sv1[3]);
            *(GAS v2u*)op = o0; *(GAS v2u*)(op + 16) = o1; }
        asm volatile("s_waitcnt lgkmcnt(0)" ::: "memory"); __builtin_amdgcn_s_barrier(); asm volatile("" ::: "memory");
    }
}
__device__ __forceinline__ void scan_zero_images(LAS unsigned char* lds, int tid) { for (int i = tid; i < (16384 + 8192) / 4; i += NTHR) *(LAS unsigned*)(lds + SC_CIMG + i * 4) = 0u; }
__device__ __forceinline__ void scan_item(const Ptrs& p, LAS unsigned char* lds, int item, int tid, int wid, int lane, int flags) {
    (void)flags;
    switch (wid) {
        case 0: case 1: case 2: case 3: scan_B(p, lds, item, tid, wid, lane); break;
        case 4: scan_A<0>(p, lds, item, lane); break;
        case 5: scan_A<1>(p, lds, item, lane); break;
        case 6: scan_A<2>(p, lds, item, lane); break;
        default: scan_A<3>(p, lds, item, lane); break;
    }
}

constexpr int NA_KR = 0, NA_VR = 65536, NA_KM = 131072, NA_VM = 133120, NA_RPB = 135168;
static_assert(NA_RPB + 4 * 15 * 32 * 4 <= LDSCTL_OFF, "NA LDS");
__device__ __forceinline__ int na_r0(int r) { return min(max(r - 4, 0), 56); }
__device__ __forceinline__ void na_block(const Ptrs& p, LAS unsigned char* lds, int item, int tid, int wave, int lane) {
    using pg8::f32x4;
    const int rb = item & 7, bh = item >> 3, h = bh & 7, b = bh >> 3;
    const int c16 = lane & 15, g = lane >> 4, seg = wave & 3, eh = wave >> 2;
    const bf16* QN = WSP(bf16, WS_QN); const bf16* KN = WSP(bf16, WS_KN); const bf16* VR = WSP(bf16, WS_VR); bf16* YB = WSP(bf16, WS_YB);
    const int st_r = tid >> 3, st_c = tid & 7;
    const int st_dst = st_r * 128 + ((st_c ^ ((st_r >> 1) & 7)) << 4);
    const bf16* ksrc = KN + ((size_t)b * LSEQ + NMETA + st_r) * NAI + h * 64 + 8 * st_c;
    const bf16* vsrc = VR + ((size_t)b * LSEQ + NMETA + st_r) * NAI + h * 64 + 8 * st_c;
    if (tid < 128) *(LAS v4u*)(lds + NA_KM + st_dst) = *(const GAS v4u*)(KN + ((size_t)b * LSEQ + st_r) * NAI + h * 64 + 8 * st_c);
    else if (tid < 256) { const int t2 = tid - 128; *(LAS v4u*)(lds + NA_VM + (t2 >> 3) * 128 + (((t2 & 7) ^ (((t2 >> 3) >> 1) & 7)) << 4)) = *(const GAS v4u*)(VR + ((size_t)b * LSEQ + (t2 >> 3)) * NAI + h * 64 + 8 * (t2 & 7)); }
    for (int i = tid; i < 4 * 15 * 32; i += NTHR) { const int s = i / 480, rem = i - s * 480, dr = rem >> 5, j = (rem & 31) + s;
        ((LAS float*)(lds + NA_RPB))[i] = (j < 31) ? p.rpb[h * 465 + dr * 31 + j] * 1.4426950408889634f : 0.f; }
    const int rfirst = 8 * rb, w0 = na_r0(rfirst);
#pragma unroll
    for (int half = 0; half < 2; ++half) {
        v4u kq[4], vq[4];
#pragma unroll
        for (int j = 0; j < 4; ++j) { const int kr = w0 + 4 * half + j; kq[j] = *(const GAS v4u*)(ksrc + (size_t)kr * 64 * NAI); vq[j] = *(const GAS v4u*)(vsrc + (size_t)kr * 64 * NAI); }
#pragma unroll
        for (int j = 0; j < 4; ++j) { const int sl = (w0 + 4 * half + j) & 7; *(LAS v4u*)(lds + NA_KR + sl * 8192 + st_dst) = kq[j]; *(LAS v4u*)(lds + NA_VR + sl * 8192 + st_dst) = vq[j]; }
    }
    __syncthreads();
    const int reg0 = min(max(16 * seg - 8, 0), 32);
    const int qcol = 16 * seg + c16, win0 = min(max(qcol - 8, 0), 48);
    const int dcb = reg0 + 4 * g - qcol + 15, bsh = dcb & 3;
    const LAS unsigned char* bias_base = lds + NA_RPB + (bsh * 480 + (dcb - bsh)) * 4;
    unsigned vmask = 0u;
#pragma unroll
    for (int ct = 0; ct < 2; ++ct)
#pragma unroll
        for (int q = 0; q < 4; ++q) { const int kcol = reg0 + 16 * ct + 4 * g + q; if (kcol >= win0 && kcol < win0 + 16) vmask |= 1u << (4 * ct + q); }
    float mb4[4];
#pragma unroll
    for (int q = 0; q < 4; ++q) mb4[q] = p.mbias[h * 16 + 4 * g + q] * 1.4426950408889634f;
    int koff[2][2];
#pragma unroll
    for (int ct = 0; ct < 2; ++ct)
#pragma unroll
        for (int ks = 0; ks < 2; ++ks) { const int tok = reg0 + 16 * ct + c16; koff[ct][ks] = tok * 128 + (((g + 4 * ks) ^ ((tok >> 1) & 7)) << 4); }
    int voff[2][2];
#pragma unroll
    for (int e2 = 0; e2 < 2; ++e2)
#pragma unroll
        for (int hl = 0; hl < 2; ++hl) { const int tok = reg0 + 16 * hl + 4 * g + (c16 >> 2), ch = 2 * (2 * eh + e2) + ((c16 & 3) >> 1); voff[e2][hl] = tok * 128 + ((ch ^ ((tok >> 1) & 7)) << 4) + 8 * (c16 & 1); }
    int vmoff[2];
#pragma unroll
    for (int e2 = 0; e2 < 2; ++e2) { const int tok = 4 * g + (c16 >> 2), ch = 2 * (2 * eh + e2) + ((c16 & 3) >> 1); vmoff[e2] = tok * 128 + ((ch ^ ((tok >> 1) & 7)) << 4) + 8 * (c16 & 1); }
    const int kmoff0 = c16 * 128 + ((g ^ ((c16 >> 1) & 7)) << 4), kmoff1 = c16 * 128 + (((g + 4) ^ ((c16 >> 1) & 7)) << 4);
    bf16x8 qn_[2];
    { const bf16* qp = QN + ((size_t)b * LSEQ + NMETA + rfirst * 64 + qcol) * NAI + h * 64 + 8 * g; qn_[0] = *(const GAS bf16x8*)qp; qn_[1] = *(const GAS bf16x8*)(qp + 32); }
    for (int rr8 = 0; rr8 < 8; ++rr8) {
        const int r = rfirst + rr8, r0 = na_r0(r);
        const bool have_new = (rr8 < 7) && (na_r0(r + 1) != r0);
        const int newrow = r0 + 8;
        v4u nk = {0, 0, 0, 0}, nv = {0, 0, 0, 0};
        if (have_new) { nk = *(const GAS v4u*)(ksrc + (size_t)newrow * 64 * NAI); nv = *(const GAS v4u*)(vsrc + (size_t)newrow * 64 * NAI); }
        const bf16x8 qf[2] = {qn_[0], qn_[1]};
        if (rr8 < 7) { const bf16* qp = QN + ((size_t)b * LSEQ + NMETA + (r + 1) * 64 + qcol) * NAI + h * 64 + 8 * g; qn_[0] = *(const GAS bf16x8*)qp; qn_[1] = *(const GAS bf16x8*)(qp + 32); }
        f32x4 X[17];
#pragma unroll
        for (int kr = 0; kr < 8; ++kr) { const LAS unsigned char* ks_ = lds + NA_KR + ((r0 + kr) & 7) * 8192;
#pragma unroll
            for (int ct = 0; ct < 2; ++ct) { const bf16x8 k0 = *(const LAS bf16x8*)(ks_ + koff[ct][0]), k1 = *(const LAS bf16x8*)(ks_ + koff[ct][1]);
                f32x4 x = __builtin_amdgcn_mfma_f32_16x16x32_bf16(k0, qf[0], (f32x4){0.f, 0.f, 0.f, 0.f}, 0, 0, 0);
                X[2 * kr + ct] = __builtin_amdgcn_mfma_f32_16x16x32_bf16(k1, qf[1], x, 0, 0, 0); } }
        { const bf16x8 k0 = *(const LAS bf16x8*)(lds + NA_KM + kmoff0), k1 = *(const LAS bf16x8*)(lds + NA_KM + kmoff1);
          f32x4 x = __builtin_amdgcn_mfma_f32_16x16x32_bf16(k0, qf[0], (f32x4){0.f, 0.f, 0.f, 0.f}, 0, 0, 0);
          X[16] = __builtin_amdgcn_mfma_f32_16x16x32_bf16(k1, qf[1], x, 0, 0, 0); }
        float mx = -INFINITY;
        const LAS unsigned char* brow = bias_base + (r0 - r + 7) * 128;
#pragma unroll
        for (int i = 0; i < 16; ++i) { const f32x4 bv = *(const LAS f32x4*)(brow + (i >> 1) * 128 + (i & 1) * 64);
#pragma unroll
            for (int q = 0; q < 4; ++q) { const float v = ((vmask >> (4 * (i & 1) + q)) & 1u) ? X[i][q] + bv[q] : -INFINITY; X[i][q] = v; mx = fmaxf(mx, v); } }
#pragma unroll
        for (int q = 0; q < 4; ++q) { const float v = X[16][q] + mb4[q]; X[16][q] = v; mx = fmaxf(mx, v); }
        mx = fmaxf(mx, __shfl_xor(mx, 16)); mx = fmaxf(mx, __shfl_xor(mx, 32));
        float sum = 0.f;
#pragma unroll
        for (int i = 0; i < 17; ++i)
#pragma unroll
            for (int q = 0; q < 4; ++q) { const float e = __builtin_amdgcn_exp2f(X[i][q] - mx); X[i][q] = e; sum += e; }
        sum += __shfl_xor(sum, 16); sum += __shfl_xor(sum, 32);
        const float inv = 1.0f / sum;
        f32x4 O[2] = {(f32x4){0.f, 0.f, 0.f, 0.f}, (f32x4){0.f, 0.f, 0.f, 0.f}};
#pragma unroll
        for (int kk = 0; kk < 8; ++kk) {
            float pf[8];
#pragma unroll
            for (int j = 0; j < 4; ++j) { pf[j] = X[2 * kk][j]; pf[4 + j] = X[2 * kk + 1][j]; }
            const bf16x8 A = pack8(pf);
            const LAS unsigned char* vs_ = lds + NA_VR + ((r0 + kk) & 7) * 8192;
#pragma unroll
            for (int e2 = 0; e2 < 2; ++e2) { const s16x4 lo = ds_tr16(vs_ + voff[e2][0]), hi = ds_tr16(vs_ + voff[e2][1]);
                O[e2] = __builtin_amdgcn_mfma_f32_16x16x32_bf16(A, cat8(lo, hi), O[e2], 0, 0, 0); } }
        { float pf[8];
#pragma unroll
          for (int j = 0; j < 4; ++j) { pf[j] = X[16][j]; pf[4 + j] = 0.f; }
          const bf16x8 A = pack8(pf);
#pragma unroll
          for (int e2 = 0; e2 < 2; ++e2) { const s16x4 lo = ds_tr16(lds + NA_VM + vmoff[e2]); const s16x4 z = {0, 0, 0, 0};
              O[e2] = __builtin_amdgcn_mfma_f32_16x16x32_bf16(A, cat8(lo, z), O[e2], 0, 0, 0); } }
#pragma unroll
        for (int q = 0; q < 4; ++q) { const float iv = __shfl(inv, 4 * g + q); bf16* op = YB + ((size_t)b * SEQ + r * 64 + 16 * seg + 4 * g + q) * NAI + h * 64 + 32 * eh + c16;
            op[0] = (bf16)f2bf(O[0][q] * iv); op[16] = (bf16)f2bf(O[1][q] * iv); }
        __syncthreads();
        if (have_new) { const int sl = newrow & 7; *(LAS v4u*)(lds + NA_KR + sl * 8192 + st_dst) = nk; *(LAS v4u*)(lds + NA_VR + sl * 8192 + st_dst) = nv; }
        __syncthreads();
    }
}

__device__ __forceinline__ void na_sync4(LAS unsigned* cnt, unsigned& epoch, int lane) {
    epoch += 4u;
    asm volatile("s_waitcnt lgkmcnt(0)" ::: "memory");
    if (lane == 0) __hip_atomic_fetch_add(cnt, 1u, __ATOMIC_RELAXED, __HIP_MEMORY_SCOPE_WORKGROUP);
    unsigned sp = 0;
    while ((unsigned)__builtin_amdgcn_readfirstlane((int)__hip_atomic_load(cnt, __ATOMIC_RELAXED, __HIP_MEMORY_SCOPE_WORKGROUP)) < epoch) { __builtin_amdgcn_s_sleep(0); if (++sp > (1u << 24)) break; }
    asm volatile("" ::: "memory");
}
__device__ __forceinline__ void na_block4(const Ptrs& p, LAS unsigned char* lds, int item, int tid4, int seg, int lane) {
    using pg8::f32x4;
    const int rb = item & 7, bh = item >> 3, h = bh & 7, b = bh >> 3;
    const int c16 = lane & 15, g = lane >> 4;
    LAS unsigned* cnt = (LAS unsigned*)(lds + MISC_OFF + 64); unsigned epoch = 0u;
    const bf16* QN = WSP(bf16, WS_QN); const bf16* KN = WSP(bf16, WS_KN); const bf16* VR = WSP(bf16, WS_VR); bf16* YB = WSP(bf16, WS_YB);
    const int st_r = tid4 >> 3, st_c = tid4 & 7;
    const int st_dst = st_r * 128 + ((st_c ^ ((st_r >> 1) & 7)) << 4), st_dst2 = (st_r + 32) * 128 + ((st_c ^ (((st_r + 32) >> 1) & 7)) << 4);
    const size_t st_2nd = (size_t)32 * NAI;
    const bf16* ksrc = KN + ((size_t)b * LSEQ + NMETA + st_r) * NAI + h * 64 + 8 * st_c;
    const bf16* vsrc = VR + ((size_t)b * LSEQ + NMETA + st_r) * NAI + h * 64 + 8 * st_c;
    if (tid4 < 128) *(LAS v4u*)(lds + NA_KM + st_dst) = *(const GAS v4u*)(KN + ((size_t)b * LSEQ + st_r) * NAI + h * 64 + 8 * st_c);
    { const int t2 = tid4 & 127; if (tid4 >= 128) *(LAS v4u*)(lds + NA_VM + (t2 >> 3) * 128 + (((t2 & 7) ^ (((t2 >> 3) >> 1) & 7)) << 4)) = *(const GAS v4u*)(VR + ((size_t)b * LSEQ + (t2 >> 3)) * NAI + h * 64 + 8 * (t2 & 7)); }
    for (int i = tid4; i < 4 * 15 * 32; i += 256) { const int s = i / 480, rem = i - s * 480, dr = rem >> 5, j = (rem & 31) + s;
        ((LAS float*)(lds + NA_RPB))[i] = (j < 31) ? p.rpb[h * 465 + dr * 31 + j] * 1.4426950408889634f : 0.f; }
    const int rfirst = 8 * rb, w0 = na_r0(rfirst);
    { v4u kq[8][2];
#pragma unroll
      for (int j = 0; j < 8; ++j) { const int kr = w0 + j; kq[j][0] = *(const GAS v4u*)(ksrc + (size_t)kr * 64 * NAI); kq[j][1] = *(const GAS v4u*)(ksrc + (size_t)kr * 64 * NAI + st_2nd); }
      __builtin_amdgcn_sched_barrier(0);
#pragma unroll
      for (int j = 0; j < 8; ++j) { const int sl = (w0 + j) & 7; *(LAS v4u*)(lds + NA_KR + sl * 8192 + st_dst) = kq[j][0]; *(LAS v4u*)(lds + NA_KR + sl * 8192 + st_dst2) = kq[j][1]; } }
    { v4u vq[8][2];
#pragma unroll
      for (int j = 0; j < 8; ++j) { const int kr = w0 + j; vq[j][0] = *(const GAS v4u*)(vsrc + (size_t)kr * 64 * NAI); vq[j][1] = *(const GAS v4u*)(vsrc + (size_t)kr * 64 * NAI + st_2nd); }
      __builtin_amdgcn_sched_barrier(0);
#pragma unroll
      for (int j = 0; j < 8; ++j) { const int sl = (w0 + j) & 7; *(LAS v4u*)(lds + NA_VR + sl * 8192 + st_dst) = vq[j][0]; *(LAS v4u*)(lds + NA_VR + sl * 8192 + st_dst2) = vq[j][1]; } }
    na_sync4(cnt, epoch, lane);
    const int reg0 = min(max(16 * seg - 8, 0), 32);
    const int qcol = 16 * seg + c16, win0 = min(max(qcol - 8, 0), 48);
    const int dcb = reg0 + 4 * g - qcol + 15, bsh = dcb & 3;
    const LAS unsigned char* bias_base = lds + NA_RPB + (bsh * 480 + (dcb - bsh)) * 4;
    unsigned vmask = 0u;
#pragma unroll
    for (int ct = 0; ct < 2; ++ct)
#pragma unroll
        for (int q = 0; q < 4; ++q) { const int kcol = reg0 + 16 * ct + 4 * g + q; if (kcol >= win0 && kcol < win0 + 16) vmask |= 1u << (4 * ct + q); }
    float mb4[4];
#pragma unroll
    for (int q = 0; q < 4; ++q) mb4[q] = p.mbias[h * 16 + 4 * g + q] * 1.4426950408889634f;
    int koff[2][2];
#pragma unroll
    for (int ct = 0; ct < 2; ++ct)
#pragma unroll
        for (int ks = 0; ks < 2; ++ks) { const int tok = reg0 + 16 * ct + c16; koff[ct][ks] = tok * 128 + (((g + 4 * ks) ^ ((tok >> 1) & 7)) << 4); }
    int voff[4][2];
#pragma unroll
    for (int e2 = 0; e2 < 4; ++e2)
#pragma unroll
        for (int hl = 0; hl < 2; ++hl) { const int tok = reg0 + 16 * hl + 4 * g + (c16 >> 2), ch = 2 * e2 + ((c16 & 3) >> 1); voff[e2][hl] = tok * 128 + ((ch ^ ((tok >> 1) & 7)) << 4) + 8 * (c16 & 1); }
    int vmoff[4];
#pragma unroll
    for (int e2 = 0; e2 < 4; ++e2) { const int tok = 4 * g + (c16 >> 2), ch = 2 * e2 + ((c16 & 3) >> 1); vmoff[e2] = tok * 128 + ((ch ^ ((tok >> 1) & 7)) << 4) + 8 * (c16 & 1); }
    const int kmoff0 = c16 * 128 + ((g ^ ((c16 >> 1) & 7)) << 4), kmoff1 = c16 * 128 + (((g + 4) ^ ((c16 >> 1) & 7)) << 4);
    bf16x8 qn_[2];
    { const bf16* qp = QN + ((size_t)b * LSEQ + NMETA + rfirst * 64 + qcol) * NAI + h * 64 + 8 * g; qn_[0] = *(const GAS bf16x8*)qp; qn_[1] = *(const GAS bf16x8*)(qp + 32); }
    for (int rr8 = 0; rr8 < 8; ++rr8) {
        const int r = rfirst + rr8, r0 = na_r0(r);
        const bool have_new = (rr8 < 7) && (na_r0(r + 1) != r0);
        const int newrow = r0 + 8;
        v4u nk = {0, 0, 0, 0}, nv = {0, 0, 0, 0}, nk2 = {0, 0, 0, 0}, nv2 = {0, 0, 0, 0};
        if (have_new) { nk = *(const GAS v4u*)(ksrc + (size_t)newrow * 64 * NAI); nv = *(const GAS v4u*)(vsrc + (size_t)newrow * 64 * NAI); nk2 = *(const GAS v4u*)(ksrc + (size_t)newrow * 64 * NAI + st_2nd); nv2 = *(const GAS v4u*)(vsrc + (size_t)newrow * 64 * NAI + st_2nd); }
        const bf16x8 qf[2] = {qn_[0], qn_[1]};
        if (rr8 < 7) { const bf16* qp = QN + ((size_t)b * LSEQ + NMETA + (r + 1) * 64 + qcol) * NAI + h * 64 + 8 * g; qn_[0] = *(const GAS bf16x8*)qp; qn_[1] = *(const GAS bf16x8*)(qp + 32); }
        f32x4 X[17];
        bf16x8 kfa[2][2][2], kfb[2][2][2];
        auto ldk = [&](bf16x8 (&kf)[2][2][2], int kp) {
#pragma unroll
            for (int k1 = 0; k1 < 2; ++k1) { const LAS unsigned char* ks_ = lds + NA_KR + ((r0 + 2 * kp + k1) & 7) * 8192;
#pragma unroll
                for (int ct = 0; ct < 2; ++ct) { kf[k1][ct][0] = *(const LAS bf16x8*)(ks_ + koff[ct][0]); kf[k1][ct][1] = *(const LAS bf16x8*)(ks_ + koff[ct][1]); } } };
        auto mmk = [&](const bf16x8 (&kf)[2][2][2], int kp) {
#pragma unroll
            for (int k1 = 0; k1 < 2; ++k1)
#pragma unroll
                for (int ct = 0; ct < 2; ++ct) { f32x4 x = __builtin_amdgcn_mfma_f32_16x16x32_bf16(kf[k1][ct][0], qf[0], (f32x4){0.f, 0.f, 0.f, 0.f}, 0, 0, 0);
                    X[2 * (2 * kp + k1) + ct] = __builtin_amdgcn_mfma_f32_16x16x32_bf16(kf[k1][ct][1], qf[1], x, 0, 0, 0); } };
        ldk(kfa, 0); __builtin_amdgcn_sched_barrier(0);
        ldk(kfb, 1); mmk(kfa, 0); __builtin_amdgcn_sched_barrier(0);
        ldk(kfa, 2); mmk(kfb, 1); __builtin_amdgcn_sched_barrier(0);
        ldk(kfb, 3); mmk(kfa, 2); __builtin_amdgcn_sched_barrier(0);
        const bf16x8 km0 = *(const LAS bf16x8*)(lds + NA_KM + kmoff0), km1 = *(const LAS bf16x8*)(lds + NA_KM + kmoff1);
        const LAS unsigned char* brow = bias_base + (r0 - r + 7) * 128;
        f32x4 bv16[16];
#pragma unroll
        for (int i = 0; i < 16; ++i) bv16[i] = *(const LAS f32x4*)(brow + (i >> 1) * 128 + (i & 1) * 64);
        s16x4 vla[2][4], vha[2][4], vlb[2][4], vhb[2][4];
        auto ldv = [&](s16x4 (&vl)[2][4], s16x4 (&vh)[2][4], int kp) {
#pragma unroll
            for (int k1 = 0; k1 < 2; ++k1) { const LAS unsigned char* vs_ = lds + NA_VR + ((r0 + 2 * kp + k1) & 7) * 8192;
#pragma unroll
                for (int e2 = 0; e2 < 4; ++e2) { vl[k1][e2] = ds_tr16(vs_ + voff[e2][0]); vh[k1][e2] = ds_tr16(vs_ + voff[e2][1]); } } };
        ldv(vla, vha, 0);
        mmk(kfb, 3);
        { f32x4 x = __builtin_amdgcn_mfma_f32_16x16x32_bf16(km0, qf[0], (f32x4){0.f, 0.f, 0.f, 0.f}, 0, 0, 0); X[16] = __builtin_amdgcn_mfma_f32_16x16x32_bf16(km1, qf[1], x, 0, 0, 0); }
        __builtin_amdgcn_sched_barrier(0);
        float mx = -INFINITY;
#pragma unroll
        for (int i = 0; i < 16; ++i) { const f32x4 bv = bv16[i];
#pragma unroll
            for (int q = 0; q < 4; ++q) { const float v = ((vmask >> (4 * (i & 1) + q)) & 1u) ? X[i][q] + bv[q] : -INFINITY; X[i][q] = v; mx = fmaxf(mx, v); } }
#pragma unroll
        for (int q = 0; q < 4; ++q) { const float v = X[16][q] + mb4[q]; X[16][q] = v; mx = fmaxf(mx, v); }
        mx = fmaxf(mx, __shfl_xor(mx, 16)); mx = fmaxf(mx, __shfl_xor(mx, 32));
        float sum = 0.f;
#pragma unroll
        for (int i = 0; i < 17; ++i)
#pragma unroll
            for (int q = 0; q < 4; ++q) { const float e = __builtin_amdgcn_exp2f(X[i][q] - mx); X[i][q] = e; sum += e; }
        sum += __shfl_xor(sum, 16); sum += __shfl_xor(sum, 32);
        const float inv = 1.0f / sum;
        f32x4 O[4] = {(f32x4){0.f, 0.f, 0.f, 0.f}, (f32x4){0.f, 0.f, 0.f, 0.f}, (f32x4){0.f, 0.f, 0.f, 0.f}, (f32x4){0.f, 0.f, 0.f, 0.f}};
        auto mmv = [&](const s16x4 (&vl)[2][4], const s16x4 (&vh)[2][4], int kp) {
#pragma unroll
            for (int k1 = 0; k1 < 2; ++k1) { const int kk = 2 * kp + k1; float pf[8];
#pragma unroll
                for (int j = 0; j < 4; ++j) { pf[j] = X[2 * kk][j]; pf[4 + j] = X[2 * kk + 1][j]; }
                const bf16x8 A = pack8(pf);
#pragma unroll
                for (int e2 = 0; e2 < 4; ++e2) O[e2] = __builtin_amdgcn_mfma_f32_16x16x32_bf16(cat8(vl[k1][e2], vh[k1][e2]), A, O[e2], 0, 0, 0); } };
        __builtin_amdgcn_sched_barrier(0);
        ldv(vlb, vhb, 1); mmv(vla, vha, 0); __builtin_amdgcn_sched_barrier(0);
        ldv(vla, vha, 2); mmv(vlb, vhb, 1); __builtin_amdgcn_sched_barrier(0);
        ldv(vlb, vhb, 3); mmv(vla, vha, 2); __builtin_amdgcn_sched_barrier(0);
        mmv(vlb, vhb, 3);
        { float pf[8];
#pragma unroll
          for (int j = 0; j < 4; ++j) { pf[j] = X[16][j]; pf[4 + j] = 0.f; }
          const bf16x8 A = pack8(pf);
#pragma unroll
          for (int e2 = 0; e2 < 4; ++e2) { const s16x4 lo = ds_tr16(lds + NA_VM + vmoff[e2]); const s16x4 z = {0, 0, 0, 0};
              O[e2] = __builtin_amdgcn_mfma_f32_16x16x32_bf16(cat8(lo, z), A, O[e2], 0, 0, 0); } }
        na_sync4(cnt, epoch, lane);
        if (have_new) { const int sl = newrow & 7; *(LAS v4u*)(lds + NA_KR + sl * 8192 + st_dst) = nk; *(LAS v4u*)(lds + NA_VR + sl * 8192 + st_dst) = nv;
            *(LAS v4u*)(lds + NA_KR + sl * 8192 + st_dst2) = nk2; *(LAS v4u*)(lds + NA_VR + sl * 8192 + st_dst2) = nv2; }
        na_sync4(cnt, epoch, lane);
        { bf16* op = YB + ((size_t)b * SEQ + r * 64 + qcol) * NAI + h * 64 + 4 * g;
#pragma unroll
          for (int e2 = 0; e2 < 4; ++e2) { v2u o; o.x = pg8::cvt_pk_safe(O[e2][0] * inv, O[e2][1] * inv); o.y = pg8::cvt_pk_safe(O[e2][2] * inv, O[e2][3] * inv); *(GAS v2u*)(op + 16 * e2) = o; } }
    }
}

__device__ __forceinline__ void p5_combine(const Ptrs& p, int gw, int NGW, int lane) {
    const bf16* XM = WSP(bf16, WS_XM); const bf16* SO = WSP(bf16, WS_SO); const bf16* HF = WSP(bf16, WS_HF); const bf16* HB = WSP(bf16, WS_HB); bf16* YA = WSP(bf16, WS_YA);
    float cw[3][16], cb[16]; load_conv_w(p, lane, cw, cb);
    float ng[16], sk[16];
#pragma unroll
    for (int q = 0; q < 4; ++q) { const f32x4 a = *(const GAS f32x4*)(p.mnorm_g + 16 * lane + 4 * q), s = *(const GAS f32x4*)(p.mskip + 16 * lane + 4 * q);
        ng[4 * q] = a.x; ng[4 * q + 1] = a.y; ng[4 * q + 2] = a.z; ng[4 * q + 3] = a.w; sk[4 * q] = s.x; sk[4 * q + 1] = s.y; sk[4 * q + 2] = s.z; sk[4 * q + 3] = s.w; }
    for (int tok = gw; tok < MTOK; tok += NGW) {
        const int b = tok >> 12, s = tok & 4095, l = s + NMETA;
        const size_t to = (size_t)tok * 1024 + 16 * lane, ro = ((size_t)b * LSEQ + l) * 1024 + 16 * lane;
        const v4u f0 = *(const GAS v4u*)(HF + to), f1 = *(const GAS v4u*)(HF + to + 8), b0 = *(const GAS v4u*)(HB + to), b1 = *(const GAS v4u*)(HB + to + 8);
        const v4u o0 = *(const GAS v4u*)(SO + ro), o1 = *(const GAS v4u*)(SO + ro + 8);
        float xc[16]; conv_silu16(XM, b, l, lane, cw, cb, xc);
        float hs[16]; float ss = 0.f;
#pragma unroll
        for (int e = 0; e < 4; ++e) { hs[2 * e] = bflo(f0[e]) + bflo(b0[e]); hs[2 * e + 1] = bfhi(f0[e]) + bfhi(b0[e]); hs[8 + 2 * e] = bflo(f1[e]) + bflo(b1[e]); hs[8 + 2 * e + 1] = bfhi(f1[e]) + bfhi(b1[e]); }
#pragma unroll
        for (int j = 0; j < 16; ++j) ss += hs[j] * hs[j];
        ss += __shfl_xor(ss, 1); ss += __shfl_xor(ss, 2); ss += __shfl_xor(ss, 4); ss += __shfl_xor(ss, 8);
        const float rs = 1.0f / sqrtf(ss * (1.f / 256.f) + EPS);
        float so[16];
#pragma unroll
        for (int e = 0; e < 4; ++e) { so[2 * e] = bflo(o0[e]); so[2 * e + 1] = bfhi(o0[e]); so[8 + 2 * e] = bflo(o1[e]); so[8 + 2 * e + 1] = bfhi(o1[e]); }
        float y[16];
#pragma unroll
        for (int j = 0; j < 16; ++j) y[j] = so[j] * (hs[j] * rs * ng[j] + sk[j] * xc[j]);
        v4u w0, w1; w0.x = pk2(y[0], y[1]); w0.y = pk2(y[2], y[3]); w0.z = pk2(y[4], y[5]); w0.w = pk2(y[6], y[7]); w1.x = pk2(y[8], y[9]); w1.y = pk2(y[10], y[11]); w1.z = pk2(y[12], y[13]); w1.w = pk2(y[14], y[15]);
        bf16* yo = YA + (size_t)(lane >> 5) * MTOK * 512 + (size_t)tok * 512 + 16 * (lane & 31);
        *(GAS v4u*)yo = w0; *(GAS v4u*)(yo + 8) = w1;
    }
}

constexpr int NPHASE = 10;
struct Args { Ptrs p; int ph_lo, ph_hi, li, flags; };
__global__ void __launch_bounds__(NTHR, 2) fwd_megakernel(Args args) {
    extern __shared__ __attribute__((aligned(16))) unsigned char lds_raw[];
    LAS unsigned char* lds = (LAS unsigned char*)lds_raw;
    const Ptrs& p = args.p;
    const int G = gridDim.x, bx = blockIdx.x;
    const int vcu = (G % 8 == 0) ? (bx % 8) * (G / 8) + bx / 8 : bx;
    const int NGW = G * NWAVES;
#define IDS() int tid = threadIdx.x; asm volatile("" : "+v"(tid)); const int lane = tid & 63, wave = __builtin_amdgcn_readfirstlane(tid >> 6), gw = vcu * NWAVES + wave; (void)lane; (void)gw
    for (int u = threadIdx.x; u < (LDS_BYTES - LDSCTL_OFF) / 4; u += NTHR) ((LAS unsigned*)(lds + LDSCTL_OFF))[u] = 0u;
    __syncthreads();
    const XcdBarrier bar = xcd_barrier_post((unsigned*)(p.ws + WS_CTL) + CW_BAR + args.li * XCD_BAR_WORDS, (volatile LAS unsigned*)(lds + MISC_OFF) + 8);
    const int lo = args.ph_lo, hi = args.ph_hi;
#define IN(k) (lo <= (k) && (k) < hi)
#define SEAM(k) do { if (IN(k) && IN((k) + 1)) xcd_barrier(bar); } while (0)
#define SEAM2(k, blk) do { if (IN(k) && IN((k) + 1)) { unsigned* const w_ = (unsigned*)(p.ws + WS_CTL) + 16384 + 1088 * (blk); sb_arrive(bar, w_); if (threadIdx.x == 0) sb_wait_lane0(bar, w_); __syncthreads(); } } while (0)

#ifdef MK_XBAR
    for (int i = 0; i < MK_XBAR; ++i) xcd_barrier(bar);
#endif
    unsigned* const sbw01 = (unsigned*)(p.ws + WS_CTL);
    if (IN(0)) { IDS(); p0_prologue<0>(p, lds, gw, NGW, wave, lane);
        if (IN(1)) sb_arrive(bar, sbw01);
        p0_prologue<1>(p, lds, gw, NGW, wave, lane);
        if (IN(1)) { if (threadIdx.x == 0) sb_wait_lane0(bar, sbw01); __syncthreads(); } }

    if (IN(1)) {
        pg8::Gemm g{WSP(bf16, WS_XN), WSP(bf16, WS_WIN), 1024, 1024, 1024, 0, nullptr, nullptr, 1 << 20}; pg8::StaticOrder S; S.init(RP, NIN, G, bx);
        EpiIn E{p.ws, p.out, p.qn_g, p.kn_g};
        pg8::gemm_phase<EpiIn, pg8::StaticOrder, true, true>(lds, g, S, E);
    } SEAM2(1, 1);


    if (IN(3)) {
        { IDS(); pg8::StaticOrder S0; S0.init(MTOK, 1024, G, bx); pg8::Unit u0; if (!S0.next(0, u0)) { u0.pm = 0; u0.pn = 0; }
          p3_head(p, lds, u0.pm, u0.pn, vcu, gw, NGW, wave, lane); }
        { pg8::Gemm g{WSP(bf16, WS_XC), WSP(bf16, WS_WQK), 256, 1024, 256, 256, nullptr, nullptr, 1 << 20}; pg8::StaticOrder S; S.init(MTOK, 1024, G, bx);
          EpiStoreBf16 E{WSP(bf16, WS_QKM), 1024};
          pg8::gemm_phase<EpiStoreBf16, pg8::StaticOrder, true, true>(lds, g, S, E); }
    } SEAM2(3, 2);

    if (IN(4)) {
        IDS();
        __syncthreads();
        scan_setup(p, lds, vcu, wave, lane);
        scan_prepass(p, lds, vcu, wave, lane);
        { unsigned* const w_ = (unsigned*)(p.ws + WS_CTL) + 16384 + 1088 * 3; sb_arrive(bar, w_); scan_zero_images(lds, tid); if (threadIdx.x == 0) sb_wait_lane0(bar, w_); __syncthreads(); }
        if (!(args.flags & 2)) scan_item(p, lds, vcu, tid, wave, lane, args.flags);
    }
    unsigned* const sbw45 = (unsigned*)(p.ws + WS_CTL) + 2240;
    if (IN(4) && IN(5)) sb_arrive(bar, sbw45);

    if (IN(5)) {
        IDS(); __syncthreads();
        const int role_idx = (wave & 1) + 2 * (wave >> 2);
        if (!(wave & 2)) { if (!(args.flags & 4)) na_block4(p, lds, vcu, role_idx * 64 + lane, role_idx, lane); }
        else {
            if (IN(4)) {
                LAS unsigned* flag = (LAS unsigned*)(lds + MISC_OFF + 96);
                if (wave == 2) { if (lane == 0) { sb_wait_lane0(bar, sbw45); __hip_atomic_store(flag, 1u, __ATOMIC_RELAXED, __HIP_MEMORY_SCOPE_WORKGROUP); } }
                unsigned sp = 0;
                while ((unsigned)__builtin_amdgcn_readfirstlane((int)__hip_atomic_load(flag, __ATOMIC_RELAXED, __HIP_MEMORY_SCOPE_WORKGROUP)) == 0u) { __builtin_amdgcn_s_sleep(1); if (++sp > (1u << 24)) break; }
                asm volatile("" ::: "memory");
            }
            p5_combine(p, vcu * 4 + role_idx, G * 4, lane);
        }
    } SEAM2(5, 4);

    if (IN(6)) {
        pg8::Gemm g{WSP(bf16, WS_YA), WSP(bf16, WS_WA), 1536, 512, 1536, 0, WSP(bf16, WS_YA) + (size_t)MTOK * 512, WSP(bf16, WS_YB), 8}; pg8::StaticOrder S; S.init(MTOK, 1024, G, bx);
        EpiMix E{WSP(bf16, WS_MIX), (const bf16*)p.out, (const bf16*)p.out + (size_t)MTOK * 1024};
        pg8::gemm_phase<EpiMix, pg8::StaticOrder, true, true>(lds, g, S, E);
    }
    unsigned* const sbw67 = (unsigned*)(p.ws + WS_CTL) + 1088;
    if (IN(6) && IN(7)) sb_arrive(bar, sbw67);

    if (IN(7)) {
        { IDS(); p_ffw<0>(p, lds, gw, NGW, wave, lane); }
        if (IN(6)) { if (threadIdx.x == 0) sb_wait_lane0(bar, sbw67); }
        __syncthreads();
        pg8::Gemm g{WSP(bf16, WS_MIX), WSP(bf16, WS_WOUT), 1024, 1024, 1024, 0, nullptr, nullptr, 1 << 20}; pg8::StaticOrder S; S.init(MTOK, 1024, G, bx);
        EpiOut E{p.x, p.out, WSP(bf16, WS_H2B), WSP(float, WS_ROWSS)};
        pg8::gemm_phase<EpiOut, pg8::StaticOrder, true, true>(lds, g, S, E);
    }
    unsigned* const sbw78 = (unsigned*)(p.ws + WS_CTL) + 16384;
    if (IN(7) && IN(8)) sb_arrive(bar, sbw78);

    if (IN(8)) {
        { IDS(); p_ffw<1>(p, lds, gw, NGW, wave, lane); }
        if (IN(7)) { if (threadIdx.x == 0) sb_wait_lane0(bar, sbw78); }
        __syncthreads();
        pg8::Gemm g{WSP(bf16, WS_H2B), WSP(bf16, WS_WFF1), 1024, 1024, 1024, 0, nullptr, nullptr, 1 << 20}; pg8::StaticOrder S; S.init(MTOK, DFF, G, bx);
        EpiFF1 E{WSP(bf16, WS_HID), WSP(float, WS_ROWSS)};
        pg8::gemm_phase<EpiFF1, pg8::StaticOrder, true, true>(lds, g, S, E);
    } SEAM2(8, 5);

    if (IN(9)) {
        pg8::Gemm g{WSP(bf16, WS_HID), WSP(bf16, WS_WFF2), 4096, 4096, 4096, 0, nullptr, nullptr, 1 << 20}; pg8::StaticOrder S; S.init(MTOK, 1024, G, bx);
        EpiFF2 E{p.out, WSP(bf16, WS_H2B)};
        pg8::gemm_phase<EpiFF2, pg8::StaticOrder, true, true>(lds, g, S, E);
    }
#undef IN
#undef SEAM
}

extern "C" void kernel_launch(void* const* d_in, const int* in_sizes, int n_in, void* d_out, int out_size, void* d_ws, size_t ws_size, hipStream_t stream) {
    static int grid = 0;
    if (grid == 0) {
        if (n_in != 21 || in_sizes[0] != MTOK * DM || out_size != MTOK * DM || ws_size < WS_END) { fprintf(stderr, "kernel_launch: unexpected shapes (n_in %d, in0 %d, out %d, ws %zu); nothing launched\n", n_in, n_in > 0 ? in_sizes[0] : -1, out_size, ws_size); grid = -1; return; }
        int dev = 0, cus = 0, per_cu = 0;
        if (hipGetDevice(&dev) != hipSuccess || hipDeviceGetAttribute(&cus, hipDeviceAttributeMultiprocessorCount, dev) != hipSuccess) { grid = -1; return; }
        if (hipFuncSetAttribute((const void*)fwd_megakernel, hipFuncAttributeMaxDynamicSharedMemorySize, LDS_BYTES) != hipSuccess) { fprintf(stderr, "kernel_launch: hipFuncSetAttribute failed\n"); grid = -1; return; }
        if (hipOccupancyMaxActiveBlocksPerMultiprocessor(&per_cu, (const void*)fwd_megakernel, NTHR, LDS_BYTES) != hipSuccess || per_cu < 1) { fprintf(stderr, "kernel_launch: occupancy query reports %d workgroups per CU\n", per_cu); per_cu = 1; }
        (void)hipGetLastError();
        grid = cus;
    }
    if (grid < 0) return;
    if (hipMemsetAsync((char*)d_ws + WS_CTL, 0, CTL_ZERO_BYTES, stream) != hipSuccess) return;
    Args a{};
    const float** pp = (const float**)&a.p;
    for (int i = 0; i < 21; ++i) pp[i] = (const float*)d_in[i];
    a.p.out = (float*)d_out; a.p.ws = (unsigned char*)d_ws;
#ifndef MK_SUBFLAGS
#define MK_SUBFLAGS 0
#endif
#if defined(MK_DUP)
#ifndef MK_DUP_END
#define MK_DUP_END (MK_DUP + 1)
#endif
    const int cuts[4][2] = {{0, MK_DUP_END}, {MK_DUP, MK_DUP_END}, {MK_DUP_END, NPHASE}, {0, 0}};
    for (int li = 0; li < 3; ++li) { if (cuts[li][0] >= cuts[li][1]) continue; a.ph_lo = cuts[li][0]; a.ph_hi = cuts[li][1]; a.li = li; a.flags = (li == 1) ? (1 | MK_SUBFLAGS) : 0;
        hipLaunchKernelGGL(fwd_megakernel, dim3(grid), dim3(NTHR), LDS_BYTES, stream, a); }
#else
    a.ph_lo = 0; a.ph_hi = NPHASE; a.li = 0; a.flags = 0;
    hipLaunchKernelGGL(fwd_megakernel, dim3(grid), dim3(NTHR), LDS_BYTES, stream, a);
#endif
}
```

Baseline: 749.0 us.

## Fuse conv/QK stage, pad FF hidden stride, relayout epilogue columns, tune barriers

Several changes land together. The mLSTM conv plus QK projection GEMM is replaced by a fused p3 path with a pre-stage that also computes the gate scalars. Scan-B inputs are preloaded while the barrier is pending. The FF hidden buffer and FF2 weights get a padded leading dimension to avoid cache-set conflicts, and epilogues use a wave-contiguous 64-column layout (WCOLS) for wider stores. On top of that, cache invalidation at the barriers moves earlier or is dropped, FF1 row scales are staged in LDS, and the gate math switches to fast exp/log. Together these aim to cut phase count, memory traffic and synchronisation latency, at the cost of a large surface for correctness bugs.

```diff
diff --git a/kernel.hip b/kernel.hip
--- a/kernel.hip
+++ b/kernel.hip
@@ -9,13 +9,14 @@
 typedef float f32x4 __attribute__((ext_vector_type(4)));
 typedef unsigned u32x4 __attribute__((ext_vector_type(4)));
 typedef unsigned u32x2 __attribute__((ext_vector_type(2)));
+typedef PG8_LAS float PG8_LAS_F;
 constexpr int BM = 256, BK = 64, HALF = 128, HTB = HALF * BK * 2  , STAGE_BYTES = 8 * HTB, NXCD = 8, WGM = 8;
 
 __host__ __device__ __forceinline__ int lds_byte(int r, int c) { const int st = (r >> 4) * 2 + (c >> 5), rr = r & 15, cc = c & 31, ob = rr * 64 + cc * 2; return st * 1024 + (ob ^ (((ob >> 9) & 1) << 5)); }
 __host__ __device__ __forceinline__ void stage_rc(int b, int& R, int& C) { const int st = b / 1024, sb = b % 1024, swz = sb ^ (((sb >> 9) & 1) << 5); R = (st >> 1) * 16 + swz / 64; C = (st & 1) * 32 + (swz % 64) / 2; }
 __host__ __device__ __forceinline__ int perm32(int rho) { const int n = rho >> 4, i = rho & 15; return 8 * (i >> 2) + 4 * n + (i & 3); }
 
-struct Unit { int pm, pn; };
+struct Unit { int pm, pn, idx; };
 struct Gemm { const bf16_t* A; const bf16_t* Bt; int K, lda, ldb, a_pn_cols; const bf16_t* A1; const bf16_t* A2; int plane_tiles; };
 
 struct StaticOrder {
@@ -38,12 +39,13 @@
     const int tid = threadIdx.x, wid = __builtin_amdgcn_readfirstlane(tid >> 6), lane = tid & 63, wr = wid >> 2, wc = wid & 3, fr = lane & 15, fq = lane >> 4;
     const int K = g.K, nt = K / BK;
     unsigned voffA[2], voffB[2];
-#pragma unroll
-    for (int i = 0; i < 2; ++i) { int R, C; stage_rc(tid * 16 + i * 8192, R, C); const int Rb = Epi::PERM ? ((R & ~31) + perm32(R & 31)) : R;
+    constexpr bool WCOLS = Epi::WCOLS;
+#pragma unroll
+    for (int i = 0; i < 2; ++i) { int R, C; stage_rc(tid * 16 + i * 8192, R, C); const int Rb = Epi::PERM ? (WCOLS ? (64 * (R >> 5) + perm32(R & 31)) : ((R & ~31) + perm32(R & 31))) : R;
         voffA[i] = (unsigned)(R * g.lda + C) * 2u; voffB[i] = (unsigned)(Rb * g.ldb + C) * 2u; }
     const size_t kstep = (size_t)(BK * 2);
-    const size_t hstepA = (size_t)HALF * g.lda * 2, hstepB = (size_t)HALF * g.ldb * 2;
-    const size_t tstepA = 2 * hstepA, tstepB = 2 * hstepB;
+    const size_t hstepA = (size_t)HALF * g.lda * 2, hstepB = (size_t)(WCOLS ? 32 : HALF) * g.ldb * 2;
+    const size_t tstepA = 2 * hstepA, tstepB = (size_t)BM * g.ldb * 2;
     const size_t pnA = (size_t)g.a_pn_cols * 2;
     const unsigned ldsw = (unsigned)wid * 1024u;
     const int aoff = lds_byte(wr * 64 + fr, fq * 8), boff = lds_byte(wc * 32 + fr, fq * 8);
@@ -126,6 +128,7 @@
         }
         if constexpr (ALIGN_EPI) { if (wr == 0) PG8_BAR; }
         { int t2 = threadIdx.x; asm volatile("" : "+v"(t2)); const int l2 = t2 & 63;
+          cur.idx = ui;
           E(acc, cur, wr, wc, l2 & 15, l2 >> 4); }
         if (!has_next) break;
 #pragma unroll
@@ -163,6 +166,7 @@
 constexpr int MTOK = BATCH * SEQ;
 constexpr int NIN = 5888;
 constexpr int MH = 4, MDV = 256, MDK = 128, NAH = 8, NADH = 64, NAI = 512, DFF = 4096;
+constexpr int HIDP = DFF + 64;
 constexpr int NCHUNK = 65;
 constexpr float EPS = 1e-6f;
 
@@ -196,7 +200,7 @@
 constexpr size_t WS_END = 256 * MiB;
 constexpr size_t SCAL_ARR = (size_t)32 * NCHUNK * 64;
 static_assert(WS_SFRAG + (size_t)32 * 64 * 6 * 1024 <= WS_WA && WS_GATES + (size_t)RP * 16 * 4 <= WS_SCAL && WS_SCAL + 3 * SCAL_ARR * 4 <= WS_ROWSS && WS_ROWSS + (size_t)MTOK * 16 * 4 <= WS_END, "small buffers");
-static_assert(WS_YB + (size_t)MTOK * 512 * 2 <= WS_RG && WS_HID + (size_t)MTOK * DFF * 2 <= WS_GATES && WS_H2B + (size_t)MTOK * DM * 2 <= WS_RC, "ws map");
+static_assert(WS_YB + (size_t)MTOK * 512 * 2 <= WS_RG && WS_HID + (size_t)MTOK * HIDP * 2 <= WS_GATES && WS_H2B + (size_t)MTOK * DM * 2 <= WS_RC, "ws map");
 constexpr int CW_BAR = 4096;
 
 constexpr int RING_BYTES = 131072;
@@ -285,7 +289,7 @@
     __syncthreads();
 }
 
-__device__ __forceinline__ void sb_arrive(const XcdBarrier& b, unsigned* w) {
+__device__ __forceinline__ void sb_arrive(const XcdBarrier& b, unsigned* w, bool inv_early = false) {
     asm volatile("s_waitcnt vmcnt(0)" ::: "memory");
     __syncthreads();
     if (threadIdx.x == 0) {
@@ -298,6 +302,7 @@
             asm volatile("s_waitcnt vmcnt(0)" ::: "memory");
             xb_add(&w[1024], 1u);
         }
+        if (inv_early) asm volatile("buffer_inv sc1" ::: "memory");
     }
 }
 __device__ __forceinline__ void sb_wait_lane0(const XcdBarrier& b, unsigned* w) {
@@ -307,6 +312,19 @@
     asm volatile("s_waitcnt vmcnt(0)" ::: "memory");
 }
 
+__device__ __forceinline__ void sb_wait_lane0_early(const XcdBarrier& b, unsigned* w) {
+    const unsigned nx = b.st[1];
+    asm volatile("buffer_inv sc1" ::: "memory");
+    XB_SPIN(xb_ld(&w[1024]) < nx, b.bar);
+    asm volatile("s_waitcnt vmcnt(0)" ::: "memory");
+}
+
+__device__ __forceinline__ void sb_wait_lane0_noinv(const XcdBarrier& b, unsigned* w) {
+    const unsigned nx = b.st[1];
+    XB_SPIN(xb_ld(&w[1024]) < nx, b.bar);
+    asm volatile("s_waitcnt vmcnt(0)" ::: "memory");
+}
+
 __device__ __forceinline__ float wave_sum(float v) {
 #pragma unroll
     for (int o = 1; o < 64; o <<= 1) v += __shfl_xor(v, o);
@@ -345,16 +363,17 @@
     LAS float* scr = (LAS float*)(lds + wave * SCR_STRIDE);
     constexpr int I_IN = 16 * (NIN / 64), I_QK = 4 * 2 * 4 * 2, I_A = 16 * 16, I_B = 8 * 16, I_O = 16 * 16;
     constexpr int NITEMS = I_IN + I_QK + I_A + I_B + I_O;
-    for (int it = (PART == 0 ? gw : I_IN + I_QK + gw); it < (PART == 0 ? I_IN + I_QK : NITEMS); it += NGW) {
+    const int gwt = wave * (NGW / NWAVES) + gw / NWAVES;
+    for (int it = (PART == 0 ? gwt : I_IN + I_QK + gwt); it < (PART == 0 ? I_IN + I_QK : NITEMS); it += NGW) {
         int r = it;
         if (r < I_IN) { const int nblk = NIN / 64, kb = r / nblk, nb = r % nblk, n0 = 64 * nb;
             int src, nv;
             int hs = 0;
             if (n0 < 2048) { src = n0; nv = 64; }
-            else if (n0 < 3072) { const int t = (n0 - 2048) >> 8, w = (n0 - 2048) & 255, bj = w >> 7, hl = (w & 127) >> 5;
-                src = (t < 2 ? 2064 : 2576) + (4 * (t & 1) + hl) * 64 + 32 * bj; nv = 64; hs = 32; }
+            else if (n0 < 3072) { const int t = (n0 - 2048) >> 8, wcq = ((n0 - 2048) & 255) >> 6;
+                src = (t < 2 ? 2064 : 2576) + (4 * (t & 1) + wcq) * 64; nv = 64; }
             else if (n0 < 3584) { src = n0 + 16; nv = 64; }
-            else if (n0 < 5632) { const int k = (n0 - 3584) >> 8, w = (n0 - 3584) & 255; src = (w < 128 ? 3600 : 4624 - 128) + 128 * k + w; nv = 64; }
+            else if (n0 < 5632) { const int k = (n0 - 3584) >> 8, wcg = ((n0 - 3584) & 255) >> 6; src = 3600 + 128 * k + 32 * wcg; nv = 64; hs = 992; }
             else if (n0 == 5632) { src = 2048; nv = 16; } else { src = 0; nv = 0; }
             p0_tr64(p.w_in, 5648, src, nv, WSP(bf16, WS_WIN), 1024, n0, 64 * kb, 0, nullptr, 1.f, scr, lane, hs); continue; } r -= I_IN;
         if (r < I_QK) { const int h = r >> 4, qk = (r >> 3) & 1, sub = r & 7, kb = sub >> 1, nb = sub & 1;
@@ -367,7 +386,7 @@
     if constexpr (PART == 1) return;
     bf16* XN = WSP(bf16, WS_XN);
     const GAS f32x4* g1 = (const GAS f32x4*)p.norm1_g + lane;
-    for (int row0 = 2 * (NGW - 1 - gw); row0 < RP; row0 += 2 * NGW) {
+    for (int row0 = 2 * (NGW - 1 - gwt); row0 < RP; row0 += 2 * NGW) {
         f32x4 v[2][4]; float s[2] = {0.f, 0.f};
 #pragma unroll
         for (int q = 0; q < 2; ++q) { const int row = row0 + q;
@@ -395,17 +414,17 @@
     constexpr int I_1 = 16 * 64, I_2 = 64 * 16;
     for (int it = gw; it < (PART == 0 ? I_1 : I_2); it += NGW) {
         if constexpr (PART == 0) p0_plain(p.w_ff1, 1024, 4096, WSP(bf16, WS_WFF1), 1024, 0, p.norm2_g, 1.f, nullptr, it, lane);
-        else p0_plain(p.w_ff2, 4096, 1024, WSP(bf16, WS_WFF2), 4096, 0, nullptr, 1.f, nullptr, it, lane);
+        else p0_plain(p.w_ff2, 4096, 1024, WSP(bf16, WS_WFF2), HIDP, 0, nullptr, 1.f, nullptr, it, lane);
     }
 }
 
 struct EpiIn {
-    static constexpr bool PERM = true; static constexpr int MID_T = -1;
+    static constexpr bool PERM = true; static constexpr int MID_T = -1; static constexpr bool WCOLS = true;
     unsigned char* ws; float* out; const float* qng; const float* kng;
     __device__ __forceinline__ void operator()(const pg8::f32x4 (&acc)[2][2][4][2], const pg8::Unit& u, int wr, int wc, int fr, int fq) const {
         using namespace pg8;
         const int row0 = u.pm * BM + wr * 64 + fr, pn = u.pn;
-        const int cl = wc * 32 + 8 * fq;
+        const int cl = wc * 64 + 8 * fq;
         if (pn == 22) {
             if (wc == 0 && fq < 2) { float* G = (float*)(ws + WS_GATES);
 #pragma unroll
@@ -441,7 +460,7 @@
         else if (pn < 8) { base = (bf16_t*)(ws + WS_SO); ldc = 1024; col = (pn - 4) * 256; sig = true; }
         else if (pn < 14) { base = (bf16_t*)(ws + WS_VR); ldc = 512; col = (pn - 12) * 256; }
         else {
-            bf16_t* GR = (bf16_t*)out; bf16_t* GB = (bf16_t*)out + (size_t)MTOK * 1024; const int gcol = (pn - 14) * 128 + cl;
+            bf16_t* GR = (bf16_t*)out; bf16_t* GB = (bf16_t*)out + (size_t)MTOK * 1024; const int gcol = (pn - 14) * 128 + wc * 32 + 8 * fq;
 #pragma unroll
             for (int ai = 0; ai < 2; ++ai)
 #pragma unroll
@@ -472,7 +491,7 @@
 #pragma unroll
                         for (int e = 0; e < 4; ++e) { v0[e] = sigmoidf_(v0[e]); v1[e] = sigmoidf_(v1[e]); } }
                     u32x4 w; w.x = cvt_pk_bf16(v0[0], v0[1]); w.y = cvt_pk_bf16(v0[2], v0[3]); w.z = cvt_pk_bf16(v1[0], v1[1]); w.w = cvt_pk_bf16(v1[2], v1[3]);
-                    *(u32x4*)(rowp + bj * HALF) = w; } }
+                    *(u32x4*)(rowp + bj * 32) = w; } }
     }
 };
 
@@ -525,14 +544,14 @@
 }
 __device__ __forceinline__ void gate_scalars(const Ptrs& p, int gw, int NGW, int lane) {
     const float* GT = WSP(float, WS_GATES); float* SB = WSP(float, WS_SCAL); float* SG = SB + SCAL_ARR; float* SPM = SG + SCAL_ARR;
-    for (int it = gw; it < 32 * NCHUNK; it += NGW) {
+    for (int it = NGW - 1 - gw; it < 32 * NCHUNK; it += NGW) {
         const int seq = it / NCHUNK, c = it - seq * NCHUNK, dir = seq & 1, h = (seq >> 1) & 3, b = seq >> 3;
         const int l = dir ? (LSEQ - 1 - 64 * c - lane) : (64 * c + lane - 48);
         float li = -1e9f, lf = 0.f;
         if (l >= 0) { const float* gr = GT + ((size_t)b * LSEQ + l) * 16 + dir * 8 + h;
             li = gr[0] + p.gate_b[(dir * 2) * 4 + h];
             const float f = gr[4] + p.gate_b[(dir * 2 + 1) * 4 + h];
-            lf = -(fmaxf(-f, 0.f) + log1pf(expf(-fabsf(f)))); }
+            lf = -(fmaxf(-f, 0.f) + __logf(1.0f + __expf(-fabsf(f)))); }
         float bs = lf;
 #pragma unroll
         for (int o = 1; o < 64; o <<= 1) { const float t = __shfl_up(bs, o); if (lane >= o) bs += t; }
@@ -589,9 +608,41 @@
     }
     asm volatile("s_waitcnt vmcnt(0)" ::: "memory"); __syncthreads();
 }
+__device__ __forceinline__ void p3_pre(const Ptrs& p, LAS unsigned char* lds, int vcu, int gw, int NGW, int wave, int lane) {
+    const bf16* XM = WSP(bf16, WS_XM);
+    const bool extra = vcu < 16;
+    const int rt = vcu & 3, hh = (vcu >> 2) & 3, c16 = lane & 15, g = lane >> 4;
+    bf16x8 bfr[2][8];
+    if (extra) {
+        v4u xa0 = {0, 0, 0, 0}, xa1, xa2 = {0, 0, 0, 0};
+        const int xrow = MTOK + 16 * rt + 2 * wave + (lane >> 5), xb = xrow / LSEQ, xl = xrow - xb * LSEQ, colx = hh * 256 + 8 * (lane & 31);
+        const bf16* r1 = XM + (size_t)xrow * DM + colx; xa1 = *(const GAS v4u*)r1; if (xl > 0) xa0 = *(const GAS v4u*)(r1 - DM); if (xl < LSEQ - 1) xa2 = *(const GAS v4u*)(r1 + DM);
+#pragma unroll
+        for (int t2 = 0; t2 < 2; ++t2) { const bf16* bp = WSP(bf16, WS_WQK) + (size_t)(hh * 256 + 16 * (2 * wave + t2) + c16) * 256 + 8 * g;
+#pragma unroll
+            for (int ks = 0; ks < 8; ++ks) bfr[t2][ks] = *(const GAS bf16x8*)(bp + 32 * ks); }
+        float cwx[3][8], cbx[8]; load_conv_w8(p, colx, cwx, cbx);
+        *(LAS v4u*)(lds + (2 * wave + (lane >> 5)) * 528 + 16 * (lane & 31)) = conv_silu8_raw(xa0, xa1, xa2, cwx, cbx);
+    }
+    gate_scalars(p, gw, NGW, lane);
+    if (extra) {
+        __syncthreads();
+        bf16x8 af[8];
+#pragma unroll
+        for (int ks = 0; ks < 8; ++ks) af[ks] = *(const LAS bf16x8*)(lds + c16 * 528 + (32 * ks + 8 * g) * 2);
+#pragma unroll
+        for (int t2 = 0; t2 < 2; ++t2) { const int nt = 2 * wave + t2;
+            f32x4 acc = (f32x4){0.f, 0.f, 0.f, 0.f};
+#pragma unroll
+            for (int ks = 0; ks < 8; ++ks) acc = __builtin_amdgcn_mfma_f32_16x16x32_bf16(bfr[t2][ks], af[ks], acc, 0, 0, 0);
+            v2u o; o.x = pg8::cvt_pk_safe(acc[0], acc[1]); o.y = pg8::cvt_pk_safe(acc[2], acc[3]);
+            *(GAS v2u*)(WSP(bf16, WS_QKM) + (size_t)(MTOK + 16 * rt + c16) * 1024 + hh * 256 + 16 * nt + 4 * g) = o; }
+    }
+    __syncthreads();
+}
 
 struct EpiStoreBf16 {
-    static constexpr bool PERM = true; static constexpr int MID_T = -1;
+    static constexpr bool PERM = true; static constexpr int MID_T = -1; static constexpr bool WCOLS = false;
     bf16* O; int ldc;
     __device__ __forceinline__ void operator()(const pg8::f32x4 (&acc)[2][2][4][2], const pg8::Unit& u, int wr, int wc, int fr, int fq) const {
         using namespace pg8;
@@ -607,11 +658,11 @@
     }
 };
 struct EpiMix {
-    static constexpr bool PERM = true; static constexpr int MID_T = 16;
+    static constexpr bool PERM = true; static constexpr int MID_T = 16; static constexpr bool WCOLS = true;
     bf16* MIX; const bf16* GA; const bf16* GB;
     __device__ __forceinline__ void mid(pg8::f32x4 (&acc)[2][2][4][2], const pg8::Unit& u, int wr, int wc, int fr, int fq) const {
         using namespace pg8;
-        int row0 = u.pm * BM + wr * 64 + fr; const int col0 = u.pn * BM + wc * 32 + 8 * fq;
+        int row0 = u.pm * BM + wr * 64 + fr; const int col0 = u.pn * BM + wc * 64 + 8 * fq;
         asm volatile("" : "+v"(row0));
 #pragma unroll
         for (int ai = 0; ai < 2; ++ai)
@@ -620,7 +671,7 @@
 #pragma unroll
                 for (int mm = 0; mm < 2; ++mm)
 #pragma unroll
-                    for (int bj = 0; bj < 2; ++bj) a[mm][bj] = *(const u32x4*)(GA + (size_t)(row0 + ai * HALF + (2 * m2 + mm) * 16) * 1024 + col0 + bj * HALF);
+                    for (int bj = 0; bj < 2; ++bj) a[mm][bj] = *(const u32x4*)(GA + (size_t)(row0 + ai * HALF + (2 * m2 + mm) * 16) * 1024 + col0 + bj * 32);
 #pragma unroll
                 for (int mm = 0; mm < 2; ++mm)
 #pragma unroll
@@ -630,62 +681,71 @@
     }
     __device__ __forceinline__ void operator()(const pg8::f32x4 (&acc)[2][2][4][2], const pg8::Unit& u, int wr, int wc, int fr, int fq) const {
         using namespace pg8;
-        const int row0 = u.pm * BM + wr * 64 + fr, col0 = u.pn * BM + wc * 32 + 8 * fq;
+        const int row0 = u.pm * BM + wr * 64 + fr, col0 = u.pn * BM + wc * 64 + 8 * fq;
 #pragma unroll
         for (int ai = 0; ai < 2; ++ai)
 #pragma unroll
             for (int m = 0; m < 4; ++m) { const size_t off = (size_t)(row0 + ai * HALF + m * 16) * 1024 + col0;
 #pragma unroll
                 for (int bj = 0; bj < 2; ++bj) { const f32x4 v0 = acc[ai][bj][m][0], v1 = acc[ai][bj][m][1];
-                    const u32x4 gv = *(const u32x4*)(GB + off + bj * HALF);
+                    const u32x4 gv = *(const u32x4*)(GB + off + bj * 32);
                     u32x4 w; w.x = cvt_pk_bf16(v0[0] * bflo(gv.x), v0[1] * bfhi(gv.x)); w.y = cvt_pk_bf16(v0[2] * bflo(gv.y), v0[3] * bfhi(gv.y)); w.z = cvt_pk_bf16(v1[0] * bflo(gv.z), v1[1] * bfhi(gv.z)); w.w = cvt_pk_bf16(v1[2] * bflo(gv.w), v1[3] * bfhi(gv.w));
-                    *(u32x4*)(MIX + off + bj * HALF) = w; } }
+                    *(u32x4*)(MIX + off + bj * 32) = w; } }
     }
 };
 struct EpiOut {
-    static constexpr bool PERM = false; static constexpr int MID_T = -1;
+    static constexpr bool PERM = true; static constexpr int MID_T = -1; static constexpr bool WCOLS = true;
     const float* X; float* OUT; bf16* H2B; float* ROWSS;
     __device__ __forceinline__ void operator()(const pg8::f32x4 (&acc)[2][2][4][2], const pg8::Unit& u, int wr, int wc, int fr, int fq) const {
         using namespace pg8;
-        const int row0 = u.pm * BM + wr * 64 + fr, col0 = u.pn * BM + wc * 32 + 4 * fq;
+        const int row0 = u.pm * BM + wr * 64 + fr, col0 = u.pn * BM + wc * 64 + 8 * fq;
 #pragma unroll
         for (int ai = 0; ai < 2; ++ai)
 #pragma unroll
             for (int m = 0; m < 4; ++m) { const int row = row0 + ai * HALF + m * 16; const size_t off = (size_t)row * 1024 + col0; float ss = 0.f;
 #pragma unroll
-                for (int bj = 0; bj < 2; ++bj)
-#pragma unroll
-                    for (int n = 0; n < 2; ++n) { const size_t o2 = off + bj * HALF + n * 16; const f32x4 xv = *(const f32x4*)(X + o2); const f32x4 hv = xv + acc[ai][bj][m][n];
-                        ss += (hv[0] * hv[0] + hv[1] * hv[1]) + (hv[2] * hv[2] + hv[3] * hv[3]);
-                        u32x2 w; w.x = cvt_pk_bf16(hv[0], hv[1]); w.y = cvt_pk_bf16(hv[2], hv[3]); *(u32x2*)(H2B + o2) = w; }
+                for (int bj = 0; bj < 2; ++bj) { const size_t o2 = off + bj * 32;
+                    const f32x4 h0 = *(const f32x4*)(X + o2) + acc[ai][bj][m][0], h1 = *(const f32x4*)(X + o2 + 4) + acc[ai][bj][m][1];
+                    ss += ((h0[0] * h0[0] + h0[1] * h0[1]) + (h0[2] * h0[2] + h0[3] * h0[3])) + ((h1[0] * h1[0] + h1[1] * h1[1]) + (h1[2] * h1[2] + h1[3] * h1[3]));
+                    u32x4 w; w.x = cvt_pk_bf16(h0[0], h0[1]); w.y = cvt_pk_bf16(h0[2], h0[3]); w.z = cvt_pk_bf16(h1[0], h1[1]); w.w = cvt_pk_bf16(h1[2], h1[3]); *(u32x4*)(H2B + o2) = w; }
                 ss += __shfl_xor(ss, 16); ss += __shfl_xor(ss, 32);
                 if (fq == 0) ROWSS[(size_t)row * 16 + u.pn * 4 + wc] = ss; }
     }
 };
 struct EpiFF1 {
-    static constexpr bool PERM = true; static constexpr int MID_T = -1;
-    bf16* HID; const float* ROWSS;
+    static constexpr bool PERM = true; static constexpr int MID_T = -1; static constexpr bool WCOLS = true;
+    bf16* HID; const pg8::PG8_LAS_F* RS;
     __device__ __forceinline__ void operator()(const pg8::f32x4 (&acc)[2][2][4][2], const pg8::Unit& u, int wr, int wc, int fr, int fq) const {
         using namespace pg8;
-        const int row0 = u.pm * BM + wr * 64 + fr, col0 = u.pn * BM + wc * 32 + 8 * fq;
+        const int row0 = u.pm * BM + wr * 64 + fr, col0 = u.pn * BM + wc * 64 + 8 * fq;
+        const PG8_LAS_F* rsu = RS + (u.idx & 3) * 256 + wr * 64 + fr;
 #pragma unroll
         for (int ai = 0; ai < 2; ++ai)
 #pragma unroll
             for (int m = 0; m < 4; ++m) { const int row = row0 + ai * HALF + m * 16;
-                const f32x4* rp = (const f32x4*)(ROWSS + (size_t)row * 16); const f32x4 a = rp[0], b = rp[1], c = rp[2], d = rp[3];
-                const float tot = ((a[0] + a[1]) + (a[2] + a[3])) + ((b[0] + b[1]) + (b[2] + b[3])) + ((c[0] + c[1]) + (c[2] + c[3])) + ((d[0] + d[1]) + (d[2] + d[3]));
-                const float rs = 1.0f / sqrtf(tot * (1.f / 1024.f) + EPS);
-                bf16* rowp = HID + (size_t)row * DFF + col0;
+                const float rs = rsu[ai * HALF + m * 16];
+                bf16* rowp = HID + (size_t)row * HIDP + col0;
 #pragma unroll
                 for (int bj = 0; bj < 2; ++bj) { f32x4 v0 = acc[ai][bj][m][0] * rs, v1 = acc[ai][bj][m][1] * rs;
 #pragma unroll
                     for (int e = 0; e < 4; ++e) { const float z0 = fmaxf(v0[e], 0.f), z1 = fmaxf(v1[e], 0.f); v0[e] = z0 * z0; v1[e] = z1 * z1; }
                     u32x4 w; w.x = cvt_pk_bf16(v0[0], v0[1]); w.y = cvt_pk_bf16(v0[2], v0[3]); w.z = cvt_pk_bf16(v1[0], v1[1]); w.w = cvt_pk_bf16(v1[2], v1[3]);
-                    *(u32x4*)(rowp + bj * HALF) = w; } }
+                    *(u32x4*)(rowp + bj * 32) = w; } }
     }
 };
+template <class Sched>
+__device__ __forceinline__ void ff1_row_scales(const float* ROWSS, const Sched& S, PG8_LAS unsigned char* lds, int tid) {
+    PG8_LAS float* T = (PG8_LAS float*)(lds + RING_BYTES);
+#pragma unroll
+    for (int j = 0; j < 2; ++j) { const int e = tid + j * NTHR, ui = e >> 8, r = e & 255; pg8::Unit u;
+        float rs = 0.f;
+        if (S.next(ui, u)) { const f32x4* rp = (const f32x4*)(ROWSS + (size_t)(u.pm * 256 + r) * 16); const f32x4 a = rp[0], b = rp[1], c = rp[2], d = rp[3];
+            const float tot = ((a[0] + a[1]) + (a[2] + a[3])) + ((b[0] + b[1]) + (b[2] + b[3])) + ((c[0] + c[1]) + (c[2] + c[3])) + ((d[0] + d[1]) + (d[2] + d[3]));
+            rs = 1.0f / sqrtf(tot * (1.f / 1024.f) + EPS); }
+        T[e] = rs; }
+}
 struct EpiFF2 {
-    static constexpr bool PERM = false; static constexpr int MID_T = -1;
+    static constexpr bool PERM = false; static constexpr int MID_T = -1; static constexpr bool WCOLS = false;
     float* OUT; const bf16* H2B;
     __device__ __forceinline__ void operator()(const pg8::f32x4 (&acc)[2][2][4][2], const pg8::Unit& u, int wr, int wc, int fr, int fq) const {
         using namespace pg8;
@@ -701,6 +761,99 @@
                         *(f32x4*)(OUT + o2) = (f32x4){bflo(hb.x), bfhi(hb.x), bflo(hb.y), bfhi(hb.y)} + acc[ai][bj][m][n]; } }
     }
 };
+
+template <class Pre>
+__device__ __forceinline__ void p3_fused(const Ptrs& p, PG8_LAS unsigned char* lds, int pm, int h, const Pre& pre) {
+    using namespace pg8;
+    const int tid = threadIdx.x, wid = __builtin_amdgcn_readfirstlane(tid >> 6), lane = tid & 63, wr = wid >> 2, wc = wid & 3, fr = lane & 15, fq = lane >> 4;
+    const bf16* XM = WSP(bf16, WS_XM);
+    PG8_LAS float* cwl = (PG8_LAS float*)(lds + RING_BYTES);
+    for (int i = tid; i < 1024; i += NTHR) { const int j = i >> 8, c = i & 255; cwl[i] = (j < 3) ? p.conv_w[(size_t)j * DM + h * 256 + c] : p.conv_b[h * 256 + c]; }
+    unsigned voffB[2];
+#pragma unroll
+    for (int i = 0; i < 2; ++i) { int R, C; stage_rc(tid * 16 + i * 8192, R, C); const int Rb = (R & ~31) + perm32(R & 31); voffB[i] = (unsigned)(Rb * 256 + C) * 2u; }
+    const char* cB = (const char*)(WSP(bf16, WS_WQK) + (size_t)h * 256 * 256);
+    const size_t hstepB = (size_t)HALF * 256 * 2, kstep = (size_t)BK * 2;
+    const unsigned ldsw = (unsigned)wid * 1024u;
+    const int aoff = lds_byte(wr * 64 + fr, fq * 8), boff = lds_byte(wc * 32 + fr, fq * 8);
+#define P3_SA(b, hh) (((b) * 2 + (hh)) * HTB)
+#define P3_SB(b, hh) ((4 + (b) * 2 + (hh)) * HTB)
+#define P3_STAGE(bufoff, gbase) do { _Pragma("unroll") for (int _i = 0; _i < 2; ++_i) \
+        __builtin_amdgcn_global_load_lds((const unsigned*)((const char*)(gbase) + voffB[_i]), (PG8_LAS unsigned*)(lds + (bufoff) + ldsw + _i * 8192), 16, 0, 0); } while (0)
+    const int pc = tid & 7, rg = tid >> 3;
+    const int rowb = 256 * pm + 4 * rg;
+    unsigned zmask = 0u;
+#pragma unroll
+    for (int j = 0; j < 4; ++j) { const int row = rowb + j, b = row / LSEQ, l = row - b * LSEQ; zmask |= (l == 0 ? 1u : 0u) << j; zmask |= (l == LSEQ - 1 ? 1u : 0u) << (4 + j); }
+    int wdst[4];
+#pragma unroll
+    for (int j = 0; j < 4; ++j) { const int r = 4 * rg + j; wdst[j] = (r >> 7) * HTB + lds_byte(r & 127, 8 * pc); }
+    const bf16* xsrc = XM + (size_t)(rowb - 1) * DM + h * 256 + 8 * pc;
+    v4u rw[6];
+    auto ldraw = [&](int t) {
+#pragma unroll
+        for (int i = 0; i < 6; ++i) { rw[i] = (v4u){0, 0, 0, 0}; if (rowb - 1 + i >= 0) rw[i] = *(const GAS v4u*)(xsrc + (size_t)i * DM + 64 * t); }
+    };
+    auto convw = [&](int t, int s) {
+        float cw[3][8], cb[8];
+#pragma unroll
+        for (int j = 0; j < 3; ++j) { const f32x4 a = *(const PG8_LAS f32x4*)(cwl + j * 256 + 64 * t + 8 * pc), b4 = *(const PG8_LAS f32x4*)(cwl + j * 256 + 64 * t + 8 * pc + 4);
+            cw[j][0] = a.x; cw[j][1] = a.y; cw[j][2] = a.z; cw[j][3] = a.w; cw[j][4] = b4.x; cw[j][5] = b4.y; cw[j][6] = b4.z; cw[j][7] = b4.w; }
+        { const f32x4 a = *(const PG8_LAS f32x4*)(cwl + 768 + 64 * t + 8 * pc), b4 = *(const PG8_LAS f32x4*)(cwl + 768 + 64 * t + 8 * pc + 4);
+          cb[0] = a.x; cb[1] = a.y; cb[2] = a.z; cb[3] = a.w; cb[4] = b4.x; cb[5] = b4.y; cb[6] = b4.z; cb[7] = b4.w; }
+#pragma unroll
+        for (int j = 0; j < 4; ++j) { const v4u z = {0, 0, 0, 0};
+            const v4u o = conv_silu8_raw(((zmask >> j) & 1u) ? z : rw[j], rw[j + 1], ((zmask >> (4 + j)) & 1u) ? z : rw[j + 2], cw, cb);
+            *(PG8_LAS v4u*)(lds + P3_SA(s, 0) + wdst[j]) = o; }
+    };
+    f32x4 acc[2][2][4][2];
+#pragma unroll
+    for (int a = 0; a < 2; ++a)
+#pragma unroll
+        for (int b = 0; b < 2; ++b)
+#pragma unroll
+            for (int m = 0; m < 4; ++m)
+#pragma unroll
+                for (int n = 0; n < 2; ++n) acc[a][b][m][n] = (f32x4){0.f, 0.f, 0.f, 0.f};
+    ldraw(0);
+    P3_STAGE(P3_SB(0, 0), cB); P3_STAGE(P3_SB(0, 1), cB + hstepB);
+    pre();
+    __syncthreads();
+    convw(0, 0);
+    asm volatile("s_waitcnt vmcnt(0) lgkmcnt(0)" ::: "memory"); __syncthreads();
+#pragma unroll 1
+    for (int t = 0; t < 4; ++t) {
+        const int s = t & 1;
+        if (t + 1 < 4) { ldraw(t + 1); P3_STAGE(P3_SB(s ^ 1, 0), cB + (size_t)(t + 1) * kstep); P3_STAGE(P3_SB(s ^ 1, 1), cB + hstepB + (size_t)(t + 1) * kstep); }
+        __builtin_amdgcn_sched_barrier(0);
+        { bf16x8 B0[2][2], B1[2][2], At[4][2];
+#pragma unroll
+          for (int n = 0; n < 2; ++n)
+#pragma unroll
+              for (int k = 0; k < 2; ++k) { B0[n][k] = *(const PG8_LAS bf16x8*)(lds + P3_SB(s, 0) + boff + n * 2048 + k * 1024); B1[n][k] = *(const PG8_LAS bf16x8*)(lds + P3_SB(s, 1) + boff + n * 2048 + k * 1024); }
+#pragma unroll
+          for (int ai = 0; ai < 2; ++ai) {
+#pragma unroll
+              for (int m = 0; m < 4; ++m)
+#pragma unroll
+                  for (int k = 0; k < 2; ++k) At[m][k] = *(const PG8_LAS bf16x8*)(lds + P3_SA(s, ai) + aoff + m * 2048 + k * 1024);
+#pragma unroll
+              for (int m = 0; m < 4; ++m)
+#pragma unroll
+                  for (int n = 0; n < 2; ++n)
+#pragma unroll
+                      for (int k = 0; k < 2; ++k) { acc[ai][0][m][n] = __builtin_amdgcn_mfma_f32_16x16x32_bf16(B0[n][k], At[m][k], acc[ai][0][m][n], 0, 0, 0);
+                          acc[ai][1][m][n] = __builtin_amdgcn_mfma_f32_16x16x32_bf16(B1[n][k], At[m][k], acc[ai][1][m][n], 0, 0, 0); } } }
+        __builtin_amdgcn_sched_barrier(0);
+        if (t + 1 < 4) convw(t + 1, s ^ 1);
+        asm volatile("s_waitcnt vmcnt(0) lgkmcnt(0)" ::: "memory"); __syncthreads();
+    }
+#undef P3_SA
+#undef P3_SB
+#undef P3_STAGE
+    { EpiStoreBf16 E{WSP(bf16, WS_QKM), 1024}; Unit u; u.pm = pm; u.pn = h; E(acc, u, wr, wc, fr, fq); }
+    asm volatile("s_waitcnt vmcnt(0)" ::: "memory"); __syncthreads();
+}
 
 __device__ __forceinline__ s16x4 ds_tr16(const LAS unsigned char* a) { return __builtin_bit_cast(s16x4, __builtin_amdgcn_ds_read_tr16_b64_v4i16((LAS s16x4*)a)); }
 __device__ __forceinline__ bf16x8 cat8(s16x4 lo, s16x4 hi) { return (bf16x8){lo[0], lo[1], lo[2], lo[3], hi[0], hi[1], hi[2], hi[3]}; }
@@ -736,26 +889,30 @@
     const int seq = item >> 3, sl = item & 7, dir = seq & 1, h = (seq >> 1) & 3, b = seq >> 3, c16 = lane & 15, g = lane >> 4;
     const int c = 8 * wid + sl, nsteps = dir ? 64 : 65;
     const bool active = c < nsteps && !(dir == 0 && c == 0);
-    for (int cc = c; cc < nsteps; cc += 64) {
-        if (!(cc < nsteps) || (dir == 0 && cc == 0)) continue;
-        const float* SG = WSP(float, WS_SCAL) + SCAL_ARR + (size_t)seq * NCHUNK * 64;
+    bool first = true;
+    {   const int cc = (dir == 0 && c == 0) ? 64 : c;
+        const bool act = cc < nsteps;
+        const float* SBq = WSP(float, WS_SCAL) + (size_t)seq * NCHUNK * 64; const float* SG = SBq + SCAL_ARR; const float* SPMq = SBq + 2 * SCAL_ARR;
         LAS float* Fl = (LAS float*)(lds + SC_FL + wid * 512);
-        { const float* SBq = WSP(float, WS_SCAL) + (size_t)seq * NCHUNK * 64; const float* SPMq = SBq + 2 * SCAL_ARR;
-          const float mc = ((const LAS float*)(lds + SC_MC))[cc], M63 = ((const LAS float*)(lds + SC_MC))[68 + cc];
-          const float Mt = fmaxf(mc, SPMq[(size_t)cc * 64 + lane]);
-          const float Fv = __expf(SG[(size_t)cc * 64 + lane] - M63), Rv = __expf(fminf(M63 - Mt, 80.f));
-          Fl[lane] = Fv; Fl[64 + lane] = Rv;
-          float* FAC = WSP(float, WS_FAC) + (size_t)(seq * 64 + (dir ? cc : cc - 1)) * FACW;
-          FAC[lane] = Fv; FAC[64 + lane] = Rv; FAC[128 + lane] = __expf(mc - Mt); FAC[192 + lane] = __expf(-(SBq[(size_t)cc * 64 + lane] + Mt)); }
-        LDS_WAIT(); asm volatile("" ::: "memory");
         const bf16* QKM = WSP(bf16, WS_QKM);
         auto rowp = [&](int t) -> const bf16* { const int l = dir ? (LSEQ - 1 - 64 * cc - t) : (64 * cc + t - 48); return QKM + ((size_t)b * LSEQ + l) * 1024 + h * 256 + 8 * g; };
         v4u* SF = (v4u*)(p.ws + WS_SFRAG) + ((size_t)(seq * 64 + (dir ? cc : cc - 1)) * 6) * 64 + lane;
-        bf16x8 qa[4][4], ka[4][4];
-#pragma unroll
-        for (int tb = 0; tb < 4; ++tb) { const bf16* qp = rowp(16 * tb + c16);
-#pragma unroll
-            for (int ks = 0; ks < 4; ++ks) { qa[tb][ks] = *(const GAS bf16x8*)(qp + 32 * ks); ka[tb][ks] = *(const GAS bf16x8*)(qp + 128 + 32 * ks); } }
+        bf16x8 qa[4][4], ka[4][4]; float sgv = 0.f, spmv = 0.f, sbv = 0.f;
+        if (act) {
+#pragma unroll
+            for (int tb = 0; tb < 4; ++tb) { const bf16* qp = rowp(16 * tb + c16);
+#pragma unroll
+                for (int ks = 0; ks < 4; ++ks) { qa[tb][ks] = *(const GAS bf16x8*)(qp + 32 * ks); ka[tb][ks] = *(const GAS bf16x8*)(qp + 128 + 32 * ks); } }
+            sgv = SG[(size_t)cc * 64 + lane]; spmv = SPMq[(size_t)cc * 64 + lane]; sbv = SBq[(size_t)cc * 64 + lane]; }
+        if (first) { scan_setup(p, lds, item, wid, lane); first = false; }
+        if (act) {
+        { const float mc = ((const LAS float*)(lds + SC_MC))[cc], M63 = ((const LAS float*)(lds + SC_MC))[68 + cc];
+          const float Mt = fmaxf(mc, spmv);
+          const float Fv = __expf(sgv - M63), Rv = __expf(fminf(M63 - Mt, 80.f));
+          Fl[lane] = Fv; Fl[64 + lane] = Rv;
+          float* FAC = WSP(float, WS_FAC) + (size_t)(seq * 64 + (dir ? cc : cc - 1)) * FACW;
+          FAC[lane] = Fv; FAC[64 + lane] = Rv; FAC[128 + lane] = __expf(mc - Mt); FAC[192 + lane] = __expf(-(sbv + Mt)); }
+        LDS_WAIT(); asm volatile("" ::: "memory");
 #pragma unroll
         for (int tb = 0; tb < 4; ++tb) {
             f32x4 X[4]; float rsum = 0.f;
@@ -777,10 +934,23 @@
                 SF[(SF_BASE(tb) + k2) * 64] = __builtin_bit_cast(v4u, pack8(sf)); }
         }
         LDS_WAIT(); asm volatile("" ::: "memory");
+        }
     }
     (void)active;
 }
-__device__ __forceinline__ void scan_B(const Ptrs& p, LAS unsigned char* lds, int item, int tid, int wid, int lane) {
+struct ScanPre { v4u rq[4], rk[4], rv; };
+__device__ __forceinline__ void scan_B_preload(const Ptrs& p, int item, int tid, ScanPre& o) {
+    const int seq = item >> 3, sl = item & 7, dir = seq & 1, h = (seq >> 1) & 3, b = seq >> 3;
+    const int qrow0 = (tid >> 4) & 15, qc = tid & 15, vrow = (tid >> 2) & 63, vpc = tid & 3;
+    auto row_l0 = [&](int t) -> int { return dir ? (LSEQ - 1 - t) : (t - 48); };
+    const bf16* QKM = WSP(bf16, WS_QKM); const bf16* XM = WSP(bf16, WS_XM);
+#pragma unroll
+    for (int i = 0; i < 4; ++i) { const int l = row_l0(qrow0 + 16 * i); o.rq[i] = (v4u){0, 0, 0, 0}; o.rk[i] = (v4u){0, 0, 0, 0};
+        if (l >= 0) { const bf16* src = QKM + ((size_t)b * LSEQ + l) * 1024 + h * 256 + 8 * qc; o.rq[i] = *(const GAS v4u*)src; o.rk[i] = *(const GAS v4u*)(src + 128); } }
+    o.rv = (v4u){0, 0, 0, 0};
+    { const int l = row_l0(vrow); if (l >= 0) o.rv = *(const GAS v4u*)(XM + ((size_t)b * LSEQ + l) * 1024 + h * 256 + 32 * sl + 8 * vpc); }
+}
+__device__ __forceinline__ void scan_B(const Ptrs& p, LAS unsigned char* lds, int item, int tid, int wid, int lane, const ScanPre& pre0) {
     using pg8::f32x4;
     const int seq = item >> 3, sl = item & 7, dir = seq & 1, h = (seq >> 1) & 3, b = seq >> 3;
     const int nsteps = dir ? 64 : 65;
@@ -799,13 +969,21 @@
     v4u rq[4], rk[4], rv, rs0, rs1 = {0, 0, 0, 0}; float rx1 = 0.f, rx2 = 0.f, rfv = 0.f;
     const float* facb = WSP(float, WS_FAC) + ((size_t)seq * 64 - (dir ? 0 : 1)) * FACW;
     const v4u* sfp = (const v4u*)(p.ws + WS_SFRAG) + ((size_t)seq * 64 - (dir ? 0 : 1)) * 384 + tid;
+    unsigned voq[4];
+#pragma unroll
+    for (int i = 0; i < 4; ++i) { const int t = qrow0 + 16 * i; voq[i] = (unsigned)((dir ? 63 - t : t) * 2048 + 16 * qc); }
+    const unsigned vov = (unsigned)((dir ? 63 - vrow : vrow) * 2048 + 16 * vpc), vof = (unsigned)tid * 4u, vofv = (unsigned)vrow * 4u, vos = (unsigned)tid * 16u;
     auto issue = [&](int c) {
-        const long long off = (long long)(c - 1) * rstep * 1024;
-#pragma unroll
-        for (int i = 0; i < 4; ++i) { rq[i] = *(const GAS v4u*)(qkp + off + i * r16); rk[i] = *(const GAS v4u*)(qkp + off + i * r16 + 128); }
-        rv = *(const GAS v4u*)(vp + off);
-        rx1 = facb[(size_t)c * FACW + tid]; rfv = facb[(size_t)c * FACW + vrow]; if (tid >= 128 && tid < 192) rx2 = facb[(size_t)c * FACW + 128 + tid];
-        rs0 = *(const GAS v4u*)(sfp + (size_t)c * 384); if (tid < 128) rs1 = *(const GAS v4u*)(sfp + (size_t)c * 384 + 256);
+        const int lo = dir ? (LSEQ - 64 - 64 * c) : (64 * c - 48);
+        const char* qb = (const char*)WSP(bf16, WS_QKM) + ((size_t)((size_t)b * LSEQ + lo) * 1024 + h * 256) * 2;
+        const char* vb = (const char*)WSP(bf16, WS_XM) + ((size_t)((size_t)b * LSEQ + lo) * 1024 + h * 256 + 32 * sl) * 2;
+        const char* fb = (const char*)(facb + (size_t)c * FACW);
+        const char* sb = (const char*)(p.ws + WS_SFRAG) + ((size_t)seq * 64 - (dir ? 0 : 1) + c) * 6144;
+#pragma unroll
+        for (int i = 0; i < 4; ++i) { rq[i] = *(const GAS v4u*)(qb + voq[i]); rk[i] = *(const GAS v4u*)(qb + voq[i] + 256); }
+        rv = *(const GAS v4u*)(vb + vov);
+        rx1 = *(const GAS float*)(fb + vof); rfv = *(const GAS float*)(fb + vofv); if (tid >= 128 && tid < 192) rx2 = *(const GAS float*)(fb + vof + 512);
+        rs0 = *(const GAS v4u*)(sb + vos); if (tid < 128) rs1 = *(const GAS v4u*)(sb + vos + 4096);
     };
     auto commit = [&](int c, int stage) {
         LAS unsigned char* S = lds + stage * SC_STAGE;
@@ -817,12 +995,10 @@
         *(LAS v4u*)(S + SC_SF + tid * 16) = rs0; if (tid < 128) *(LAS v4u*)(S + SC_SF + (256 + tid) * 16) = rs1;
         *(LAS float*)(S + SC_S + tid * 4) = rx1; if (tid >= 128 && tid < 192) *(LAS float*)(S + SC_S + (128 + tid) * 4) = rx2;
     };
-    { const bf16* QKM = WSP(bf16, WS_QKM); const bf16* XM = WSP(bf16, WS_XM);
-#pragma unroll
-      for (int i = 0; i < 4; ++i) { const int l = row_l(0, qrow0 + 16 * i); rq[i] = (v4u){0, 0, 0, 0}; rk[i] = (v4u){0, 0, 0, 0};
-          if (l >= 0) { const bf16* src = QKM + ((size_t)b * LSEQ + l) * 1024 + h * 256 + 8 * qc; rq[i] = *(const GAS v4u*)src; rk[i] = *(const GAS v4u*)(src + 128); } }
-      rv = (v4u){0, 0, 0, 0};
-      { const int l = row_l(0, vrow); if (l >= 0) rv = *(const GAS v4u*)(XM + ((size_t)b * LSEQ + l) * 1024 + h * 256 + 32 * sl + 8 * vpc); }
+    {
+#pragma unroll
+      for (int i = 0; i < 4; ++i) { rq[i] = pre0.rq[i]; rk[i] = pre0.rk[i]; }
+      rv = pre0.rv;
       { const float x1 = (farr == 0 ? SG : SPM)[ft], x2 = (farr == 3) ? SB[ft] : 0.f;
         const float mc = ((const LAS float*)(lds + SC_MC))[0], M63 = ((const LAS float*)(lds + SC_MC))[68], Mt = fmaxf(mc, x1);
         if (farr == 0) rx1 = __expf(x1 - M63); else if (farr == 1) rx1 = __expf(fminf(M63 - Mt, 80.f)); else if (farr == 2) rx1 = __expf(mc - Mt); else rx1 = __expf(-(x2 + Mt));
@@ -933,10 +1109,10 @@
     }
 }
 __device__ __forceinline__ void scan_zero_images(LAS unsigned char* lds, int tid) { for (int i = tid; i < (16384 + 8192) / 4; i += NTHR) *(LAS unsigned*)(lds + SC_CIMG + i * 4) = 0u; }
-__device__ __forceinline__ void scan_item(const Ptrs& p, LAS unsigned char* lds, int item, int tid, int wid, int lane, int flags) {
+__device__ __forceinline__ void scan_item(const Ptrs& p, LAS unsigned char* lds, int item, int tid, int wid, int lane, int flags, const ScanPre& pre0) {
     (void)flags;
     switch (wid) {
-        case 0: case 1: case 2: case 3: scan_B(p, lds, item, tid, wid, lane); break;
+        case 0: case 1: case 2: case 3: scan_B(p, lds, item, tid, wid, lane, pre0); break;
         case 4: scan_A<0>(p, lds, item, lane); break;
         case 5: scan_A<1>(p, lds, item, lane); break;
         case 6: scan_A<2>(p, lds, item, lane); break;
@@ -1258,16 +1434,16 @@
     const int lo = args.ph_lo, hi = args.ph_hi;
 #define IN(k) (lo <= (k) && (k) < hi)
 #define SEAM(k) do { if (IN(k) && IN((k) + 1)) xcd_barrier(bar); } while (0)
-#define SEAM2(k, blk) do { if (IN(k) && IN((k) + 1)) { unsigned* const w_ = (unsigned*)(p.ws + WS_CTL) + 16384 + 1088 * (blk); sb_arrive(bar, w_); if (threadIdx.x == 0) sb_wait_lane0(bar, w_); __syncthreads(); } } while (0)
+#define SEAM2(k, blk) do { if (IN(k) && IN((k) + 1)) { unsigned* const w_ = (unsigned*)(p.ws + WS_CTL) + 16384 + 1088 * (blk); sb_arrive(bar, w_); if (threadIdx.x == 0) sb_wait_lane0_early(bar, w_); __syncthreads(); } } while (0)
 
 #ifdef MK_XBAR
     for (int i = 0; i < MK_XBAR; ++i) xcd_barrier(bar);
 #endif
     unsigned* const sbw01 = (unsigned*)(p.ws + WS_CTL);
     if (IN(0)) { IDS(); p0_prologue<0>(p, lds, gw, NGW, wave, lane);
-        if (IN(1)) sb_arrive(bar, sbw01);
+        if (IN(1)) sb_arrive(bar, sbw01, true);
         p0_prologue<1>(p, lds, gw, NGW, wave, lane);
-        if (IN(1)) { if (threadIdx.x == 0) sb_wait_lane0(bar, sbw01); __syncthreads(); } }
+        if (IN(1)) { if (threadIdx.x == 0) sb_wait_lane0_noinv(bar, sbw01); __syncthreads(); } }
 
     if (IN(1)) {
         pg8::Gemm g{WSP(bf16, WS_XN), WSP(bf16, WS_WIN), 1024, 1024, 1024, 0, nullptr, nullptr, 1 << 20}; pg8::StaticOrder S; S.init(RP, NIN, G, bx);
@@ -1277,20 +1453,17 @@
 
 
     if (IN(3)) {
-        { IDS(); pg8::StaticOrder S0; S0.init(MTOK, 1024, G, bx); pg8::Unit u0; if (!S0.next(0, u0)) { u0.pm = 0; u0.pn = 0; }
-          p3_head(p, lds, u0.pm, u0.pn, vcu, gw, NGW, wave, lane); }
-        { pg8::Gemm g{WSP(bf16, WS_XC), WSP(bf16, WS_WQK), 256, 1024, 256, 256, nullptr, nullptr, 1 << 20}; pg8::StaticOrder S; S.init(MTOK, 1024, G, bx);
-          EpiStoreBf16 E{WSP(bf16, WS_QKM), 1024};
-          pg8::gemm_phase<EpiStoreBf16, pg8::StaticOrder, true, true>(lds, g, S, E); }
+        IDS(); pg8::StaticOrder S0; S0.init(MTOK, 1024, G, bx); pg8::Unit u0; bool has = S0.next(0, u0);
+        auto pre = [&]() { if (!(args.flags & 8)) p3_pre(p, lds, vcu, gw, NGW, wave, lane); else __syncthreads(); };
+        if (has && !(args.flags & 16)) p3_fused(p, lds, u0.pm, u0.pn, pre); else pre();
     } SEAM2(3, 2);
 
     if (IN(4)) {
         IDS();
         __syncthreads();
-        scan_setup(p, lds, vcu, wave, lane);
         scan_prepass(p, lds, vcu, wave, lane);
-        { unsigned* const w_ = (unsigned*)(p.ws + WS_CTL) + 16384 + 1088 * 3; sb_arrive(bar, w_); scan_zero_images(lds, tid); if (threadIdx.x == 0) sb_wait_lane0(bar, w_); __syncthreads(); }
-        if (!(args.flags & 2)) scan_item(p, lds, vcu, tid, wave, lane, args.flags);
+        { unsigned* const w_ = (unsigned*)(p.ws + WS_CTL) + 16384 + 1088 * 3; ScanPre pre0; sb_arrive(bar, w_); scan_zero_images(lds, tid); if (wave < 4) scan_B_preload(p, vcu, tid, pre0); if (threadIdx.x == 0) sb_wait_lane0_early(bar, w_); __syncthreads();
+        if (!(args.flags & 2)) scan_item(p, lds, vcu, tid, wave, lane, args.flags, pre0); }
     }
     unsigned* const sbw45 = (unsigned*)(p.ws + WS_CTL) + 2240;
     if (IN(4) && IN(5)) sb_arrive(bar, sbw45);
@@ -1302,7 +1475,7 @@
         else {
             if (IN(4)) {
                 LAS unsigned* flag = (LAS unsigned*)(lds + MISC_OFF + 96);
-                if (wave == 2) { if (lane == 0) { sb_wait_lane0(bar, sbw45); __hip_atomic_store(flag, 1u, __ATOMIC_RELAXED, __HIP_MEMORY_SCOPE_WORKGROUP); } }
+                if (wave == 2) { if (lane == 0) { sb_wait_lane0_early(bar, sbw45); __hip_atomic_store(flag, 1u, __ATOMIC_RELAXED, __HIP_MEMORY_SCOPE_WORKGROUP); } }
                 unsigned sp = 0;
                 while ((unsigned)__builtin_amdgcn_readfirstlane((int)__hip_atomic_load(flag, __ATOMIC_RELAXED, __HIP_MEMORY_SCOPE_WORKGROUP)) == 0u) { __builtin_amdgcn_s_sleep(1); if (++sp > (1u << 24)) break; }
                 asm volatile("" ::: "memory");
@@ -1317,30 +1490,31 @@
         pg8::gemm_phase<EpiMix, pg8::StaticOrder, true, true>(lds, g, S, E);
     }
     unsigned* const sbw67 = (unsigned*)(p.ws + WS_CTL) + 1088;
-    if (IN(6) && IN(7)) sb_arrive(bar, sbw67);
+    if (IN(6) && IN(7)) sb_arrive(bar, sbw67, true);
 
     if (IN(7)) {
         { IDS(); p_ffw<0>(p, lds, gw, NGW, wave, lane); }
-        if (IN(6)) { if (threadIdx.x == 0) sb_wait_lane0(bar, sbw67); }
+        if (IN(6)) { if (threadIdx.x == 0) sb_wait_lane0_noinv(bar, sbw67); }
         __syncthreads();
         pg8::Gemm g{WSP(bf16, WS_MIX), WSP(bf16, WS_WOUT), 1024, 1024, 1024, 0, nullptr, nullptr, 1 << 20}; pg8::StaticOrder S; S.init(MTOK, 1024, G, bx);
         EpiOut E{p.x, p.out, WSP(bf16, WS_H2B), WSP(float, WS_ROWSS)};
         pg8::gemm_phase<EpiOut, pg8::StaticOrder, true, true>(lds, g, S, E);
     }
     unsigned* const sbw78 = (unsigned*)(p.ws + WS_CTL) + 16384;
-    if (IN(7) && IN(8)) sb_arrive(bar, sbw78);
+    if (IN(7) && IN(8)) sb_arrive(bar, sbw78, true);
 
     if (IN(8)) {
         { IDS(); p_ffw<1>(p, lds, gw, NGW, wave, lane); }
-        if (IN(7)) { if (threadIdx.x == 0) sb_wait_lane0(bar, sbw78); }
+        if (IN(7)) { if (threadIdx.x == 0) sb_wait_lane0_noinv(bar, sbw78); }
         __syncthreads();
         pg8::Gemm g{WSP(bf16, WS_H2B), WSP(bf16, WS_WFF1), 1024, 1024, 1024, 0, nullptr, nullptr, 1 << 20}; pg8::StaticOrder S; S.init(MTOK, DFF, G, bx);
-        EpiFF1 E{WSP(bf16, WS_HID), WSP(float, WS_ROWSS)};
+        { IDS(); ff1_row_scales(WSP(float, WS_ROWSS), S, lds, tid); }
+        EpiFF1 E{WSP(bf16, WS_HID), (const pg8::PG8_LAS_F*)(lds + RING_BYTES)};
         pg8::gemm_phase<EpiFF1, pg8::StaticOrder, true, true>(lds, g, S, E);
     } SEAM2(8, 5);
 
     if (IN(9)) {
-        pg8::Gemm g{WSP(bf16, WS_HID), WSP(bf16, WS_WFF2), 4096, 4096, 4096, 0, nullptr, nullptr, 1 << 20}; pg8::StaticOrder S; S.init(MTOK, 1024, G, bx);
+        pg8::Gemm g{WSP(bf16, WS_HID), WSP(bf16, WS_WFF2), 4096, HIDP, HIDP, 0, nullptr, nullptr, 1 << 20}; pg8::StaticOrder S; S.init(MTOK, 1024, G, bx);
         EpiFF2 E{p.out, WSP(bf16, WS_H2B)};
         pg8::gemm_phase<EpiFF2, pg8::StaticOrder, true, true>(lds, g, S, E);
     }
```

Result: faster. 716.2 us (-4.4%).
